# Performance work log

Measured on AMD Instinct MI355X. Metric: run time of the kernel, lower is better.

## Reference

```python
"""Interleaved hybrid diffusion / flow-matching backbone, DEPTH layers, context as an un-noised prefix.

Inputs:  x (BATCH, SEQ, D_MODEL) noisy latent tokens on a grid of width GRID_W,
         c (BATCH, D_MODEL) conditioning vector, ctx (BATCH, CTX_LEN, D_MODEL) context tokens,
         c_ctx (D_MODEL,) learned constant modulation vector for context tokens, plus all weights.
Output:  (BATCH, SEQ, D_MODEL) latent stream after the final RMSNorm.
Layer i: half-step SwiGLU -> token mixer (i mod 3) -> half-step SwiGLU, all adaLN-modulated.
Mixers: 0 = multi-head latent attention (axial 2-D rotary on the decoupled key),
        1 = grouped-query attention with q/k RMSNorm and axial 2-D rotary,
        2 = 2-D neighbourhood attention with learned relative-position bias.
"""
import jax, jax.numpy as jnp
from jax import lax

D_MODEL = 1024
BATCH = 8
SEQ = 4096
DEPTH = 4

GRID_W = 64
CTX_LEN = 256
N_MIXERS = 3
D_FF = 2816
EPS = 1e-6
Q_BLOCK = 128
ROPE_THETA = 10000.0
N_MOD = 9

A_HEADS = 8
A_NOPE = 128
A_ROPE = 64
A_V = 128
A_Q_RANK = 384
A_KV_RANK = 256

B_HEADS = 8
B_KV_HEADS = 2
B_HEAD_DIM = 128
B_GROUP = B_HEADS // B_KV_HEADS

C_HEADS = 16
C_HEAD_DIM = 64
C_WIN_ROWS = 8
C_WIN_COLS = 16

N_A_LAYERS = (DEPTH + 2) // 3
N_B_LAYERS = (DEPTH + 1) // 3
N_C_LAYERS = DEPTH // 3


def rmsnorm(x, g):
    xf = x.astype(jnp.float32)
    y = xf * lax.rsqrt(jnp.mean(xf * xf, axis=-1, keepdims=True) + EPS)
    return (y * g.astype(jnp.float32)).astype(x.dtype)


def axial_rope(rows, rot_dim):
    n = rot_dim // 4
    inv_freq = ROPE_THETA ** (-jnp.arange(n, dtype=jnp.float32) / n)
    t = jnp.arange(rows * GRID_W, dtype=jnp.int32)
    r = (t // GRID_W).astype(jnp.float32)
    col = (t % GRID_W).astype(jnp.float32)
    ang = jnp.concatenate([r[:, None] * inv_freq[None, :], col[:, None] * inv_freq[None, :]], axis=-1)
    return jnp.cos(ang), jnp.sin(ang)


def apply_rope(x, cos, sin):
    half = x.shape[-1] // 2
    xf = x.astype(jnp.float32)
    x1, x2 = xf[..., :half], xf[..., half:]
    cs, sn = cos[None, :, None, :], sin[None, :, None, :]
    return jnp.concatenate([x1 * cs - x2 * sn, x2 * cs + x1 * sn], axis=-1).astype(x.dtype)


def blocked_attention(q, k, v, scale):
    b, t, hk, g, dk = q.shape
    nb = t // Q_BLOCK
    qb = jnp.moveaxis(q.reshape(b, nb, Q_BLOCK, hk, g, dk), 1, 0)

    def one_block(qi):
        s = jnp.einsum('bqhgd,bshd->bhgqs', qi, k, preferred_element_type=jnp.float32) * scale
        p = jax.nn.softmax(s, axis=-1).astype(v.dtype)
        return jnp.einsum('bhgqs,bshd->bqhgd', p, v)

    o = lax.map(one_block, qb)
    return jnp.moveaxis(o, 0, 1).reshape(b, t, hk * g * v.shape[-1])


def half_ffn(x, g, shift, scale, gate, w13, w2):
    h = rmsnorm(x, g) * (1 + scale) + shift
    hg, hu = jnp.split(h @ w13, 2, axis=-1)
    return x + 0.5 * gate * ((jax.nn.silu(hg) * hu) @ w2)


def mla_qkv(h, w_in, q_norm_g, kv_norm_g, w_uq, w_ukv, rope, with_q):
    b, t, _ = h.shape
    if with_q:
        proj = h @ w_in
        c_q, rest = proj[..., :A_Q_RANK], proj[..., A_Q_RANK:]
    else:
        rest = h @ w_in[:, A_Q_RANK:]
    c_kv, k_r = rest[..., :A_KV_RANK], rest[..., A_KV_RANK:]
    kv = (rmsnorm(c_kv, kv_norm_g) @ w_ukv).reshape(b, t, A_HEADS, A_NOPE + A_V)
    k_nope, v = kv[..., :A_NOPE], kv[..., A_NOPE:]
    k_r = k_r[:, :, None, :]
    if rope is not None:
        k_r = apply_rope(k_r, *rope)
    k = jnp.concatenate([k_nope, jnp.broadcast_to(k_r, (b, t, A_HEADS, A_ROPE))], axis=-1)
    q = None
    if with_q:
        q = (rmsnorm(c_q, q_norm_g) @ w_uq).reshape(b, t, A_HEADS, A_NOPE + A_ROPE)
        if rope is not None:
            q = jnp.concatenate([q[..., :A_NOPE], apply_rope(q[..., A_NOPE:], *rope)], axis=-1)
    return q, k, v


def mixer_mla(h, hc, w_in, q_norm_g, kv_norm_g, w_uq, w_ukv, w_o, rope, ctx_out):
    scale = (A_NOPE + A_ROPE) ** -0.5
    q, k, v = mla_qkv(h, w_in, q_norm_g, kv_norm_g, w_uq, w_ukv, rope, True)
    qc, kc, vc = mla_qkv(hc, w_in, q_norm_g, kv_norm_g, w_uq, w_ukv, None, ctx_out)
    o_lat = blocked_attention(q[:, :, :, None], jnp.concatenate([kc, k], axis=1),
                              jnp.concatenate([vc, v], axis=1), scale) @ w_o
    o_ctx = None
    if ctx_out:
        o_ctx = blocked_attention(qc[:, :, :, None], kc, vc, scale) @ w_o
    return o_lat, o_ctx


def gqa_qkv(h, w_qkv, q_norm_g, k_norm_g, rope, with_q):
    b, t, _ = h.shape
    qw = B_HEADS * B_HEAD_DIM
    kw = B_KV_HEADS * B_HEAD_DIM
    if with_q:
        proj = h @ w_qkv
        q, rest = proj[..., :qw], proj[..., qw:]
    else:
        rest = h @ w_qkv[:, qw:]
    k = rmsnorm(rest[..., :kw].reshape(b, t, B_KV_HEADS, B_HEAD_DIM), k_norm_g)
    v = rest[..., kw:].reshape(b, t, B_KV_HEADS, B_HEAD_DIM)
    if rope is not None:
        k = apply_rope(k, *rope)
    if with_q:
        q = rmsnorm(q.reshape(b, t, B_HEADS, B_HEAD_DIM), q_norm_g)
        if rope is not None:
            q = apply_rope(q, *rope)
        q = q.reshape(b, t, B_KV_HEADS, B_GROUP, B_HEAD_DIM)
    else:
        q = None
    return q, k, v


def mixer_gqa(h, hc, w_qkv, q_norm_g, k_norm_g, w_o, rope, ctx_out):
    scale = B_HEAD_DIM ** -0.5
    q, k, v = gqa_qkv(h, w_qkv, q_norm_g, k_norm_g, rope, True)
    qc, kc, vc = gqa_qkv(hc, w_qkv, q_norm_g, k_norm_g, None, ctx_out)
    o_lat = blocked_attention(q, jnp.concatenate([kc, k], axis=1),
                              jnp.concatenate([vc, v], axis=1), scale) @ w_o
    o_ctx = None
    if ctx_out:
        o_ctx = blocked_attention(qc, kc, vc, scale) @ w_o
    return o_lat, o_ctx


def mixer_neighbourhood(h, hc, w_qkv, rpb, w_o, ctx_out):
    b, t, _ = h.shape
    rows = t // GRID_W
    kr = min(C_WIN_ROWS, rows)
    hd = C_HEADS * C_HEAD_DIM
    scale = C_HEAD_DIM ** -0.5
    proj = h @ w_qkv
    qg = proj[..., :hd].reshape(b, rows, GRID_W, C_HEADS, C_HEAD_DIM)
    kg = proj[..., hd:2 * hd].reshape(b, rows, GRID_W, C_HEADS, C_HEAD_DIM)
    vg = proj[..., 2 * hd:].reshape(b, rows, GRID_W, C_HEADS, C_HEAD_DIM)
    tc = hc.shape[1]
    if ctx_out:
        pc = hc @ w_qkv
        qc = pc[..., :hd].reshape(b, tc, C_HEADS, C_HEAD_DIM)
        pc = pc[..., hd:]
    else:
        pc = hc @ w_qkv[:, hd:]
    kc = pc[..., :hd].reshape(b, tc, C_HEADS, C_HEAD_DIM)
    vc = pc[..., hd:].reshape(b, tc, C_HEADS, C_HEAD_DIM)

    cols = jnp.arange(GRID_W, dtype=jnp.int32)
    col_start = jnp.clip(cols - C_WIN_COLS // 2, 0, GRID_W - C_WIN_COLS)
    col_idx = col_start[:, None] + jnp.arange(C_WIN_COLS, dtype=jnp.int32)[None, :]
    col_off = col_idx - cols[:, None] + (C_WIN_COLS - 1)

    def one_row(r):
        r0 = jnp.clip(r - kr // 2, 0, rows - kr)
        k_rows = lax.dynamic_slice_in_dim(kg, r0, kr, axis=1)
        v_rows = lax.dynamic_slice_in_dim(vg, r0, kr, axis=1)
        k_win = k_rows[:, :, col_idx]
        v_win = v_rows[:, :, col_idx]
        q_r = lax.dynamic_index_in_dim(qg, r, axis=1, keepdims=False)
        s_loc = jnp.einsum('bqhd,bkqwhd->bhqkw', q_r, k_win, preferred_element_type=jnp.float32) * scale
        row_off = r0 + jnp.arange(kr, dtype=jnp.int32) - r + (C_WIN_ROWS - 1)
        bias = rpb[:, row_off[:, None, None], col_off[None, :, :]]
        s_loc = s_loc + jnp.transpose(bias, (0, 2, 1, 3)).astype(jnp.float32)[None]
        s_ctx = jnp.einsum('bqhd,bchd->bhqc', q_r, kc, preferred_element_type=jnp.float32) * scale
        s = jnp.concatenate([s_ctx, s_loc.reshape(b, C_HEADS, GRID_W, kr * C_WIN_COLS)], axis=-1)
        p = jax.nn.softmax(s, axis=-1).astype(vg.dtype)
        p_ctx = p[..., :tc]
        p_loc = p[..., tc:].reshape(b, C_HEADS, GRID_W, kr, C_WIN_COLS)
        return (jnp.einsum('bhqc,bchd->bqhd', p_ctx, vc)
                + jnp.einsum('bhqkw,bkqwhd->bqhd', p_loc, v_win))

    o = lax.map(one_row, jnp.arange(rows, dtype=jnp.int32))
    o_lat = jnp.moveaxis(o, 0, 1).reshape(b, t, hd) @ w_o
    o_ctx = None
    if ctx_out:
        o_ctx = blocked_attention(qc[:, :, :, None], kc, vc, scale) @ w_o
    return o_lat, o_ctx


def _dense(k, shape, fan_in, gain=1.0):
    return jax.random.normal(k, shape, jnp.float32) * (gain * fan_in ** -0.5)


def _gain(k, shape):
    return 1.0 + 0.02 * jax.random.normal(k, shape, jnp.float32)


def setup_inputs(seed: int = 0) -> dict:
    key = jax.random.key(seed)
    ks = jax.random.split(key, 32)
    D = D_MODEL
    return {
        'x': jax.random.normal(ks[0], (BATCH, SEQ, D), jnp.float32),
        'c': jax.random.normal(ks[1], (BATCH, D), jnp.float32),
        'ctx': jax.random.normal(ks[2], (BATCH, CTX_LEN, D), jnp.float32),
        'c_ctx': jax.random.normal(ks[3], (D,), jnp.float32),
        'norm_g': _gain(ks[4], (DEPTH, 3, D)),
        'w_mod': _dense(ks[5], (DEPTH, D, N_MOD * D), D, 0.5),
        'b_mod': 0.02 * jax.random.normal(ks[6], (DEPTH, N_MOD * D), jnp.float32),
        'ffn1_w13': _dense(ks[7], (DEPTH, D, 2 * D_FF), D),
        'ffn1_w2': _dense(ks[8], (DEPTH, D_FF, D), D_FF),
        'ffn2_w13': _dense(ks[9], (DEPTH, D, 2 * D_FF), D),
        'ffn2_w2': _dense(ks[10], (DEPTH, D_FF, D), D_FF),
        'a_w_in': _dense(ks[11], (N_A_LAYERS, D, A_Q_RANK + A_KV_RANK + A_ROPE), D),
        'a_q_norm': _gain(ks[12], (N_A_LAYERS, A_Q_RANK)),
        'a_kv_norm': _gain(ks[13], (N_A_LAYERS, A_KV_RANK)),
        'a_w_uq': _dense(ks[14], (N_A_LAYERS, A_Q_RANK, A_HEADS * (A_NOPE + A_ROPE)), A_Q_RANK),
        'a_w_ukv': _dense(ks[15], (N_A_LAYERS, A_KV_RANK, A_HEADS * (A_NOPE + A_V)), A_KV_RANK),
        'a_w_o': _dense(ks[16], (N_A_LAYERS, A_HEADS * A_V, D), A_HEADS * A_V),
        'b_w_qkv': _dense(ks[17], (N_B_LAYERS, D, (B_HEADS + 2 * B_KV_HEADS) * B_HEAD_DIM), D),
        'b_q_norm': _gain(ks[18], (N_B_LAYERS, B_HEAD_DIM)),
        'b_k_norm': _gain(ks[19], (N_B_LAYERS, B_HEAD_DIM)),
        'b_w_o': _dense(ks[20], (N_B_LAYERS, B_HEADS * B_HEAD_DIM, D), B_HEADS * B_HEAD_DIM),
        'c_w_qkv': _dense(ks[21], (N_C_LAYERS, D, 3 * C_HEADS * C_HEAD_DIM), D),
        'c_rpb': 0.1 * jax.random.normal(ks[22], (N_C_LAYERS, C_HEADS, 2 * C_WIN_ROWS - 1, 2 * C_WIN_COLS - 1), jnp.float32),
        'c_w_o': _dense(ks[23], (N_C_LAYERS, C_HEADS * C_HEAD_DIM, D), C_HEADS * C_HEAD_DIM),
        'final_norm_g': _gain(ks[24], (D,)),
    }


def reference(x, c, ctx, c_ctx, norm_g, w_mod, b_mod, ffn1_w13, ffn1_w2, ffn2_w13, ffn2_w2,
              a_w_in, a_q_norm, a_kv_norm, a_w_uq, a_w_ukv, a_w_o,
              b_w_qkv, b_q_norm, b_k_norm, b_w_o,
              c_w_qkv, c_rpb, c_w_o, final_norm_g):
    rows = x.shape[1] // GRID_W
    rope_a = axial_rope(rows, A_ROPE)
    rope_b = axial_rope(rows, B_HEAD_DIM)
    xc = ctx
    sc = jax.nn.silu(c)[:, None, :]
    scc = jax.nn.silu(c_ctx)
    for i in range(DEPTH):
        ctx_out = i < DEPTH - 1
        m = jnp.split(sc @ w_mod[i] + b_mod[i], N_MOD, axis=-1)
        mc = jnp.split(scc @ w_mod[i] + b_mod[i], N_MOD, axis=-1)
        x = half_ffn(x, norm_g[i, 0], m[0], m[1], m[2], ffn1_w13[i], ffn1_w2[i])
        xc = half_ffn(xc, norm_g[i, 0], mc[0], mc[1], mc[2], ffn1_w13[i], ffn1_w2[i])
        h = rmsnorm(x, norm_g[i, 1]) * (1 + m[4]) + m[3]
        hc = rmsnorm(xc, norm_g[i, 1]) * (1 + mc[4]) + mc[3]
        kind, j = i % N_MIXERS, i // N_MIXERS
        if kind == 0:
            o, oc = mixer_mla(h, hc, a_w_in[j], a_q_norm[j], a_kv_norm[j], a_w_uq[j], a_w_ukv[j], a_w_o[j], rope_a, ctx_out)
        elif kind == 1:
            o, oc = mixer_gqa(h, hc, b_w_qkv[j], b_q_norm[j], b_k_norm[j], b_w_o[j], rope_b, ctx_out)
        else:
            o, oc = mixer_neighbourhood(h, hc, c_w_qkv[j], c_rpb[j], c_w_o[j], ctx_out)
        x = x + m[5] * o
        x = half_ffn(x, norm_g[i, 2], m[6], m[7], m[8], ffn2_w13[i], ffn2_w2[i])
        if ctx_out:
            xc = xc + mc[5] * oc
            xc = half_ffn(xc, norm_g[i, 2], mc[6], mc[7], mc[8], ffn2_w13[i], ffn2_w2[i])
    return rmsnorm(x, final_norm_g)
```

## Files before the change

kernel.hip:

```cpp
#include <hip/hip_runtime.h>
#include <hip/hip_bf16.h>
#include <hip/hip_cooperative_groups.h>
#include <cstdio>
#include <cstdint>
namespace cg = cooperative_groups;
namespace pg8 {
#define PG8_LAS __attribute__((address_space(3)))
typedef unsigned short bf16_t;
typedef short bf16x8 __attribute__((ext_vector_type(8)));
typedef float f32x4 __attribute__((ext_vector_type(4)));
typedef unsigned u32x4 __attribute__((ext_vector_type(4)));
constexpr int BM = 256, BK = 64, HALF = 128, HTB = HALF * BK * 2  , STAGE_BYTES = 8 * HTB, NXCD = 8, WGM = 8;

__host__ __device__ __forceinline__ int lds_byte(int r, int c) { const int st = (r >> 4) * 2 + (c >> 5), rr = r & 15, cc = c & 31, ob = rr * 64 + cc * 2; return st * 1024 + (ob ^ (((ob >> 9) & 1) << 5)); }
__host__ __device__ __forceinline__ void stage_rc(int b, int& R, int& C) { const int st = b / 1024, sb = b % 1024, swz = sb ^ (((sb >> 9) & 1) << 5); R = (st >> 1) * 16 + swz / 64; C = (st & 1) * 32 + (swz % 64) / 2; }
__host__ __device__ __forceinline__ int perm32(int rho) { const int n = rho >> 4, i = rho & 15; return 8 * (i >> 2) + 4 * n + (i & 3); }

struct Unit { int pm, pn; };
struct Gemm { const bf16_t* A; const bf16_t* Bt; int M, N, K; };

struct StaticOrder {
    int nM, nN, nwg, G, c;
    __host__ __device__ void init(int M, int N, int G_, int c_) { nM = M / BM; nN = N / BM; nwg = nM * nN; G = G_; c = c_; }
    __host__ __device__ bool next(int i, Unit& u) const {
        const long L = (long)i * G + c; if (L >= nwg) return false;
        int wgid = (int)L; { const int q = nwg / NXCD, r = nwg % NXCD, xcd = wgid % NXCD, off = wgid / NXCD; wgid = (xcd < r ? xcd * (q + 1) : r * (q + 1) + (xcd - r) * q) + off; }
        const int nig = WGM * nN, gid = wgid / nig, fm = gid * WGM, gsz = (nM - fm) < WGM ? (nM - fm) : WGM;
        u.pm = fm + ((wgid % nig) % gsz); u.pn = (wgid % nig) / gsz; return true;
    }
    __device__ __forceinline__ void a_ready(const Unit&) const {}
    __device__ __forceinline__ void done(const Unit&) const {}
};

__device__ __forceinline__ unsigned cvt_pk_bf16(float lo, float hi) { unsigned r; asm volatile("v_cvt_pk_bf16_f32 %0, %1, %2" : "=v"(r) : "v"(lo), "v"(hi)); return r; }
typedef float f32x2 __attribute__((ext_vector_type(2)));
__device__ __forceinline__ f32x2 gelu_pk(f32x2 v) {
    const f32x2 av = __builtin_elementwise_abs(v), d = av * 0.2316418882f + 1.0f;
    f32x2 t; t.x = __builtin_amdgcn_rcpf(d.x); t.y = __builtin_amdgcn_rcpf(d.y);
    f32x2 q = t * 0.5307027145f + (-0.7265760135f); q = q * t + 0.7107068705f; q = q * t + (-0.142248368f); q = q * t + 0.127414796f; q = q * t;
    const f32x2 s = (v * v) * (-0.72134752044f);
    f32x2 e; e.x = __builtin_amdgcn_exp2f(s.x); e.y = __builtin_amdgcn_exp2f(s.y);
    const f32x2 m = v * (q * e), r = v - m;
    f32x2 o; o.x = v.x < 0.f ? m.x : r.x; o.y = v.y < 0.f ? m.y : r.y; return o;
}

template <int ACT  > struct EpiBf16 {
    static constexpr bool PERM = true, AFTER_DRAIN = false; static_assert(ACT == 0 || ACT == 1, "EpiBf16: ACT is 0 (none) or 1 (gelu_pk)");
    bf16_t* O; int ldc; const float* bias; int split_cols; size_t split_stride; float scale0;
    __device__ __forceinline__ void operator()(const f32x4 (&acc)[2][2][4][2], const Unit& u, int wr, int wc, int fr, int fq) const {
        const int row0 = u.pm * BM + wr * 64 + fr; int colt = u.pn * BM; bf16_t* base = O;
        float sc = 1.f; if (split_cols) { const int t = colt / split_cols; base += (size_t)t * split_stride; colt -= t * split_cols; if (t == 0) sc = scale0; }
        const int col0 = colt + wc * 32 + 8 * fq, bcol0 = u.pn * BM + wc * 32 + 8 * fq;
        f32x4 bv[2][2];
#pragma unroll
        for (int bj = 0; bj < 2; ++bj)
#pragma unroll
            for (int n = 0; n < 2; ++n) bv[bj][n] = bias ? *(const f32x4*)(bias + bcol0 + bj * HALF + 4 * n) : (f32x4){0.f, 0.f, 0.f, 0.f};
#pragma unroll
        for (int ai = 0; ai < 2; ++ai)
#pragma unroll
            for (int m = 0; m < 4; ++m) { bf16_t* rowp = base + (size_t)(row0 + ai * HALF + m * 16) * ldc + col0;
#pragma unroll
                for (int bj = 0; bj < 2; ++bj) { f32x4 v0 = acc[ai][bj][m][0] + bv[bj][0], v1 = acc[ai][bj][m][1] + bv[bj][1];
                    if (ACT == 1) { f32x2 a = gelu_pk((f32x2){v0[0], v0[1]}), b = gelu_pk((f32x2){v0[2], v0[3]}), c = gelu_pk((f32x2){v1[0], v1[1]}), d = gelu_pk((f32x2){v1[2], v1[3]});
                        v0 = (f32x4){a.x, a.y, b.x, b.y}; v1 = (f32x4){c.x, c.y, d.x, d.y}; }
                    v0 = v0 * sc; v1 = v1 * sc; u32x4 w; w.x = cvt_pk_bf16(v0[0], v0[1]); w.y = cvt_pk_bf16(v0[2], v0[3]); w.z = cvt_pk_bf16(v1[0], v1[1]); w.w = cvt_pk_bf16(v1[2], v1[3]);
                    *(u32x4*)(rowp + bj * HALF) = w; } }
    }
};

__device__ __forceinline__ float silu_f(float g) { return g * __builtin_amdgcn_rcpf(1.0f + __builtin_amdgcn_exp2f(-1.4426950408889634f * g)); }
struct EpiSwiglu {
    static constexpr bool PERM = true, AFTER_DRAIN = false;
    bf16_t* O; int ldc;
    __device__ __forceinline__ void operator()(const f32x4 (&acc)[2][2][4][2], const Unit& u, int wr, int wc, int fr, int fq) const {
        const int row0 = u.pm * BM + wr * 64 + fr; const int col0 = u.pn * HALF + wc * 32 + 8 * fq;
#pragma unroll
        for (int ai = 0; ai < 2; ++ai)
#pragma unroll
            for (int m = 0; m < 4; ++m) { bf16_t* rowp = O + (size_t)(row0 + ai * HALF + m * 16) * ldc + col0;
                const f32x4 g0 = acc[ai][0][m][0], g1 = acc[ai][0][m][1], u0 = acc[ai][1][m][0], u1 = acc[ai][1][m][1];
                f32x4 v0, v1;
#pragma unroll
                for (int i = 0; i < 4; ++i) { v0[i] = silu_f(g0[i]) * u0[i]; v1[i] = silu_f(g1[i]) * u1[i]; }
                u32x4 w; w.x = cvt_pk_bf16(v0[0], v0[1]); w.y = cvt_pk_bf16(v0[2], v0[3]); w.z = cvt_pk_bf16(v1[0], v1[1]); w.w = cvt_pk_bf16(v1[2], v1[3]);
                *(u32x4*)rowp = w; }
    }
};
struct EpiRes {
    static constexpr bool PERM = false, AFTER_DRAIN = false;
    const float* srcL; const float* srcC; float* dstL; float* dstC; const float* gate; float f;
    __device__ __forceinline__ void operator()(const f32x4 (&acc)[2][2][4][2], const Unit& u, int wr, int wc, int fr, int fq) const {
        const int pm = u.pm; const int mb = pm < 128 ? (pm >> 4) : 8;
        const float* src = pm < 128 ? srcL + (size_t)pm * 256 * 1024 : srcC + (size_t)(pm - 128) * 256 * 1024;
        float* dst = pm < 128 ? dstL + (size_t)pm * 256 * 1024 : dstC + (size_t)(pm - 128) * 256 * 1024;
        const float* gp = gate + (size_t)mb * 9216;
        const int col0 = u.pn * BM + wc * 32 + 4 * fq;
        f32x4 gv[2][2];
#pragma unroll
        for (int bj = 0; bj < 2; ++bj)
#pragma unroll
            for (int n = 0; n < 2; ++n) gv[bj][n] = *(const f32x4*)(gp + col0 + bj * HALF + n * 16) * f;
#pragma unroll
        for (int ai = 0; ai < 2; ++ai)
#pragma unroll
            for (int m = 0; m < 4; ++m) { const int r = ai * HALF + wr * 64 + m * 16 + fr; const size_t off = (size_t)r * 1024 + col0;
#pragma unroll
                for (int bj = 0; bj < 2; ++bj)
#pragma unroll
                    for (int n = 0; n < 2; ++n) { const f32x4 b = *(const f32x4*)(src + off + bj * HALF + n * 16);
                        *(f32x4*)(dst + off + bj * HALF + n * 16) = b + gv[bj][n] * acc[ai][bj][m][n]; } }
    }
};
template <class Epi, class Sched, bool ALIGN_EPI = false, bool SP2 = false>
__device__ __forceinline__ void gemm_phase(PG8_LAS unsigned char* lds, const Gemm g, const Sched& S, const Epi& E) {
    int tid_ = threadIdx.x; asm volatile("" : "+v"(tid_)); const int tid = tid_, wid = __builtin_amdgcn_readfirstlane(tid >> 6), lane = tid & 63, wr = wid >> 2, wc = wid & 3, fr = lane & 15, fq = lane >> 4;
    const int K = g.K, nt = K / BK;
    unsigned voffA[2], voffB[2];
#pragma unroll
    for (int i = 0; i < 2; ++i) { int R, C; stage_rc(tid * 16 + i * 8192, R, C); const int Rb = Epi::PERM ? ((R & ~31) + perm32(R & 31)) : R;
        voffA[i] = (unsigned)(R * K + C) * 2u; voffB[i] = (unsigned)(Rb * K + C) * 2u; }
    const size_t kstep = (size_t)(BK * 2);
    const size_t hstep = (size_t)HALF * K * 2;
    const size_t tstep = 2 * hstep;
    const unsigned ldsw = (unsigned)wid * 1024u;
    const int aoff = lds_byte(wr * 64 + fr, fq * 8), boff = lds_byte(wc * 32 + fr, fq * 8);
#define PG8_SA(b, h) (((b) * 2 + (h)) * HTB)
#define PG8_SB(b, h) ((4 + (b) * 2 + (h)) * HTB)
#define PG8_STAGE(bufoff, gbase, voff) do { _Pragma("unroll") for (int _i = 0; _i < 2; ++_i) \
        __builtin_amdgcn_global_load_lds((const unsigned*)((const char*)(gbase) + (voff)[_i]), (PG8_LAS unsigned*)(lds + (bufoff) + ldsw + _i * 8192), 16, 0, 0); } while (0)
#define PG8_LDA(dst, b, h) do { _Pragma("unroll") for (int m = 0; m < 4; ++m) _Pragma("unroll") for (int k = 0; k < 2; ++k) dst[m][k] = *(const PG8_LAS bf16x8*)(lds + PG8_SA(b, h) + aoff + m * 2048 + k * 1024); } while (0)
#define PG8_LDB(dst, b, h) do { _Pragma("unroll") for (int n = 0; n < 2; ++n) _Pragma("unroll") for (int k = 0; k < 2; ++k) dst[n][k] = *(const PG8_LAS bf16x8*)(lds + PG8_SB(b, h) + boff + n * 2048 + k * 1024); } while (0)
#define PG8_MMA(ai, bj, At, Bt) do { __builtin_amdgcn_s_setprio(1); _Pragma("unroll") for (int m = 0; m < 4; ++m) _Pragma("unroll") for (int n = 0; n < 2; ++n) _Pragma("unroll") for (int k = 0; k < 2; ++k) \
        acc[ai][bj][m][n] = __builtin_amdgcn_mfma_f32_16x16x32_bf16(Bt[n][k], At[m][k], acc[ai][bj][m][n], 0, 0, 0); __builtin_amdgcn_s_setprio(0); } while (0)
#define PG8_WAIT_V(n) asm volatile("s_waitcnt vmcnt(" #n ")" ::: "memory")
#define PG8_WAIT_L(n) asm volatile("s_waitcnt lgkmcnt(" #n ")" ::: "memory")
#define PG8_BAR __builtin_amdgcn_s_barrier()
#define PG8_SCHED __builtin_amdgcn_sched_barrier(0)
    Unit cur, nxt; int ui = 0;
    if (!S.next(0, cur)) return;
    f32x4 acc[2][2][4][2];
#pragma unroll
    for (int a = 0; a < 2; ++a)
#pragma unroll
        for (int b = 0; b < 2; ++b)
#pragma unroll
            for (int m = 0; m < 4; ++m)
#pragma unroll
                for (int n = 0; n < 2; ++n) acc[a][b][m][n] = (f32x4){0.f, 0.f, 0.f, 0.f};
    bf16x8 At[4][2], B0[2][2], B1[2][2];
    const char* cA = (const char*)g.A + (size_t)cur.pm * tstep; const char* cB = (const char*)g.Bt + (size_t)cur.pn * tstep;
    S.a_ready(cur);
    if constexpr (SP2) {
        PG8_STAGE(PG8_SB(0, 0), cB, voffB); PG8_STAGE(PG8_SB(0, 1), cB + hstep, voffB); PG8_STAGE(PG8_SA(0, 0), cA, voffA); PG8_STAGE(PG8_SA(0, 1), cA + hstep, voffA);
        if (wr == 1) PG8_BAR;
        PG8_WAIT_V(2); PG8_BAR;
        PG8_STAGE(PG8_SB(1, 0), cB + kstep, voffB); PG8_STAGE(PG8_SA(1, 0), cA + kstep, voffA); PG8_STAGE(PG8_SB(1, 1), cB + hstep + kstep, voffB);
        PG8_WAIT_V(6); PG8_BAR;
    } else {
        PG8_STAGE(PG8_SB(0, 0), cB, voffB); PG8_STAGE(PG8_SA(0, 0), cA, voffA); PG8_STAGE(PG8_SB(0, 1), cB + hstep, voffB); PG8_STAGE(PG8_SA(0, 1), cA + hstep, voffA);
        if (wr == 1) PG8_BAR;
        PG8_WAIT_V(4); PG8_BAR;
        PG8_STAGE(PG8_SB(1, 0), cB + kstep, voffB); PG8_STAGE(PG8_SA(1, 0), cA + kstep, voffA); PG8_STAGE(PG8_SB(1, 1), cB + hstep + kstep, voffB);
        PG8_WAIT_V(6); PG8_BAR;
    }
    for (;;) {
        const bool has_next = S.next(ui + 1, nxt);
        const char* nA = has_next ? (const char*)g.A + (size_t)nxt.pm * tstep : cA; const char* nB = has_next ? (const char*)g.Bt + (size_t)nxt.pn * tstep : cB;
        for (int t = 0; t < nt; t += 2) {
            const bool last = (t == nt - 2);
            const char* a1 = cA + (size_t)(t + 1) * kstep;
            const char* a2 = last ? nA : cA + (size_t)(t + 2) * kstep; const char* b2 = last ? nB : cB + (size_t)(t + 2) * kstep;
            const char* a3 = a2 + kstep; const char* b3 = b2 + kstep;
            if (last && has_next) S.a_ready(nxt);
            if constexpr (SP2) {
            PG8_LDB(B0, 0, 0); PG8_LDB(B1, 0, 1); PG8_SCHED; PG8_LDA(At, 0, 0); PG8_STAGE(PG8_SA(1, 1), a1 + hstep, voffA);
            PG8_WAIT_V(8); PG8_WAIT_L(0); PG8_BAR; PG8_MMA(0, 0, At, B0); PG8_MMA(0, 1, At, B1); PG8_BAR; PG8_SCHED;
            PG8_LDA(At, 0, 1); PG8_STAGE(PG8_SB(0, 0), b2, voffB); PG8_STAGE(PG8_SB(0, 1), b2 + hstep, voffB); PG8_STAGE(PG8_SA(0, 0), a2, voffA);
            PG8_WAIT_V(8); PG8_WAIT_L(0); PG8_BAR; PG8_MMA(1, 0, At, B0); PG8_MMA(1, 1, At, B1); PG8_BAR; PG8_SCHED;
            PG8_LDB(B0, 1, 0); PG8_LDB(B1, 1, 1); PG8_SCHED; PG8_LDA(At, 1, 0); PG8_STAGE(PG8_SA(0, 1), a2 + hstep, voffA);
            PG8_WAIT_V(8); PG8_WAIT_L(0); PG8_BAR; PG8_MMA(0, 0, At, B0); PG8_MMA(0, 1, At, B1); PG8_BAR; PG8_SCHED;
            PG8_LDA(At, 1, 1); PG8_STAGE(PG8_SB(1, 0), b3, voffB); PG8_STAGE(PG8_SB(1, 1), b3 + hstep, voffB); PG8_STAGE(PG8_SA(1, 0), a3, voffA);
            PG8_WAIT_V(8); PG8_WAIT_L(0); PG8_BAR; PG8_MMA(1, 0, At, B0); PG8_MMA(1, 1, At, B1); PG8_BAR; PG8_SCHED;
            } else {
            PG8_LDB(B0, 0, 0); PG8_SCHED; PG8_LDA(At, 0, 0); PG8_STAGE(PG8_SA(1, 1), a1 + hstep, voffA);
            PG8_WAIT_L(8); PG8_BAR; PG8_WAIT_L(0); PG8_MMA(0, 0, At, B0); PG8_BAR; PG8_SCHED;
            PG8_LDB(B1, 0, 1); PG8_STAGE(PG8_SB(0, 0), b2, voffB);
            PG8_BAR; PG8_WAIT_L(0); PG8_MMA(0, 1, At, B1); PG8_BAR;
            PG8_LDA(At, 0, 1); PG8_STAGE(PG8_SA(0, 0), a2, voffA);
            PG8_BAR; PG8_WAIT_L(0); PG8_MMA(1, 0, At, B0); PG8_BAR; PG8_SCHED;
            PG8_STAGE(PG8_SB(0, 1), b2 + hstep, voffB);
            PG8_WAIT_V(6); PG8_BAR; PG8_MMA(1, 1, At, B1); PG8_BAR;
            PG8_LDB(B0, 1, 0); PG8_SCHED; PG8_LDA(At, 1, 0); PG8_STAGE(PG8_SA(0, 1), a2 + hstep, voffA);
            PG8_WAIT_L(8); PG8_BAR; PG8_WAIT_L(0); PG8_MMA(0, 0, At, B0); PG8_BAR; PG8_SCHED;
            PG8_LDB(B1, 1, 1); PG8_STAGE(PG8_SB(1, 0), b3, voffB);
            PG8_BAR; PG8_WAIT_L(0); PG8_MMA(0, 1, At, B1); PG8_BAR;
            PG8_LDA(At, 1, 1); PG8_STAGE(PG8_SA(1, 0), a3, voffA);
            PG8_BAR; PG8_WAIT_L(0); PG8_MMA(1, 0, At, B0); PG8_BAR; PG8_SCHED;
            PG8_STAGE(PG8_SB(1, 1), b3 + hstep, voffB);
            PG8_WAIT_V(6); PG8_BAR; PG8_MMA(1, 1, At, B1); PG8_BAR;
            }
        }
        if constexpr (ALIGN_EPI) { if (wr == 0) PG8_BAR; }
        if constexpr (!Epi::AFTER_DRAIN) { E(acc, cur, wr, wc, fr, fq); S.done(cur); }
        if (!has_next) break;
#pragma unroll
        for (int a = 0; a < 2; ++a)
#pragma unroll
            for (int b = 0; b < 2; ++b)
#pragma unroll
                for (int m = 0; m < 4; ++m)
#pragma unroll
                    for (int n = 0; n < 2; ++n) acc[a][b][m][n] = (f32x4){0.f, 0.f, 0.f, 0.f};
        cur = nxt; cA = nA; cB = nB; ++ui;
        if constexpr (ALIGN_EPI) { if (wr == 1) PG8_BAR; }
    }
    PG8_WAIT_V(0);
    if constexpr (!ALIGN_EPI) { if (wr == 0) PG8_BAR; }
    PG8_BAR;
    if constexpr (Epi::AFTER_DRAIN) { E.fused(acc, cur, wr, wc, fr, fq, lds, wid, lane); S.done(cur); }
#undef PG8_SA
#undef PG8_SB
#undef PG8_STAGE
#undef PG8_LDA
#undef PG8_LDB
#undef PG8_MMA
#undef PG8_WAIT_V
#undef PG8_WAIT_L
#undef PG8_BAR
#undef PG8_SCHED
}
}

namespace att {
typedef unsigned short bf16_t;
using bf16x8 = __attribute__((ext_vector_type(8))) short;
using s16x4  = __attribute__((ext_vector_type(4))) short;
using f32x16 = __attribute__((ext_vector_type(16))) float;
using u32x4  = __attribute__((ext_vector_type(4))) unsigned;
#define SBAR() __builtin_amdgcn_sched_barrier(0)
__device__ __forceinline__ int crow(int r, int hi) { return (r & 3) + 8 * (r >> 2) + 4 * hi; }
__device__ __forceinline__ unsigned cvtpk(float lo, float hi) { unsigned r; asm volatile("v_cvt_pk_bf16_f32 %0, %1, %2" : "=v"(r) : "v"(lo), "v"(hi)); return r; }
__device__ __forceinline__ bf16x8 ld8(const bf16_t* p) { return *reinterpret_cast<const bf16x8*>(p); }
__device__ __forceinline__ unsigned short f2bf1(float f) { unsigned u = __builtin_bit_cast(unsigned, f); return (unsigned short)((u + 0x7fffu + ((u >> 16) & 1u)) >> 16); }

struct AUnit {
  const bf16_t* q;
  const bf16_t* k1c; const bf16_t* k1l;
  const bf16_t* k2c; const bf16_t* k2l;
  const bf16_t* vc; const bf16_t* vl;
  bf16_t* o;
  int nt, nctx; float C;
  int R0, klo; const float* rpb;
};

__device__ __forceinline__ void partialSM(f32x16& p0, f32x16& p1, float& m_reg, float& mn, float& alpha, const float C, const float thr) {
  float pmax = p0[0];
#pragma unroll
  for (int r = 1; r < 16; ++r) pmax = fmaxf(pmax, p0[r]);
#pragma unroll
  for (int r = 0; r < 16; ++r) pmax = fmaxf(pmax, p1[r]);
  { auto rr = __builtin_amdgcn_permlane32_swap(__float_as_uint(pmax), __float_as_uint(pmax), false, false);
    pmax = fmaxf(__uint_as_float(rr[0]), __uint_as_float(rr[1])); }
  if (__builtin_expect(__all(pmax - m_reg <= thr), 1)) { mn = m_reg; alpha = 1.f; }
  else { mn = fmaxf(m_reg, pmax); alpha = __builtin_amdgcn_exp2f((m_reg - mn) * C); m_reg = mn; }
  float mnC = -mn * C;
#pragma unroll
  for (int r = 0; r < 16; ++r) p0[r] = fmaf(p0[r], C, mnC);
#pragma unroll
  for (int r = 0; r < 16; ++r) p1[r] = fmaf(p1[r], C, mnC);
#pragma unroll
  for (int r = 0; r < 16; ++r) p0[r] = __builtin_amdgcn_exp2f(p0[r]);
}
__device__ __forceinline__ void finishSM(f32x16& p0, f32x16& p1, float alpha, float& l_reg, bf16x8& pa0, bf16x8& pa1, bf16x8& pa2, bf16x8& pa3) {
#pragma unroll
  for (int r = 0; r < 16; ++r) p1[r] = __builtin_amdgcn_exp2f(p1[r]);
  float ps = 0;
#pragma unroll
  for (int r = 0; r < 16; ++r) ps += p0[r];
#pragma unroll
  for (int r = 0; r < 16; ++r) ps += p1[r];
  { auto rr = __builtin_amdgcn_permlane32_swap(__float_as_uint(ps), __float_as_uint(ps), false, false);
    ps = __uint_as_float(rr[0]) + __uint_as_float(rr[1]); }
  l_reg = l_reg * alpha + ps;
#define PK4(P, BASE, OUT) do { unsigned a0 = cvtpk(P[BASE + 0], P[BASE + 1]), a1 = cvtpk(P[BASE + 2], P[BASE + 3]);   \
    unsigned b0 = cvtpk(P[BASE + 4], P[BASE + 5]), b1 = cvtpk(P[BASE + 6], P[BASE + 7]);                              \
    auto r0 = __builtin_amdgcn_permlane32_swap(a0, b0, false, false); auto r1 = __builtin_amdgcn_permlane32_swap(a1, b1, false, false); \
    u32x4 w = {r0[0], r1[0], r0[1], r1[1]}; OUT = *reinterpret_cast<bf16x8*>(&w); } while (0)
  PK4(p0, 0, pa0); PK4(p0, 8, pa1); PK4(p1, 0, pa2); PK4(p1, 8, pa3);
#undef PK4
}
template <int DK> __device__ __forceinline__ int kswz(int row, int colB) { return row * (DK * 2) + (colB ^ ((row & 7) << 4)); }
template <int DK> __device__ __forceinline__ void qkt(f32x16& p0, f32x16& p1, const char* Ks, const bf16x8* qr, const char* qlds, int r32, int hi) {
  p0 = f32x16{}; p1 = f32x16{};
#pragma unroll
  for (int d0 = 0; d0 < DK / 16; ++d0) { int cb = (d0 * 16 + hi * 8) * 2;
    bf16x8 b0 = *reinterpret_cast<const bf16x8*>(Ks + kswz<DK>(r32, cb));
    bf16x8 b1 = *reinterpret_cast<const bf16x8*>(Ks + kswz<DK>(32 + r32, cb));
    bf16x8 qf;
    if (DK == 192 && d0 >= 8) qf = *reinterpret_cast<const bf16x8*>(qlds + (d0 - 8) * 1024); else qf = qr[d0 < 8 ? d0 : 0];
    p0 = __builtin_amdgcn_mfma_f32_32x32x16_bf16(b0, qf, p0, 0, 0, 0);
    p1 = __builtin_amdgcn_mfma_f32_32x32x16_bf16(b1, qf, p1, 0, 0, 0); }
}
template <int DV> __device__ __forceinline__ int v_st(int k, int c) { const int kk = (k & ~0xC) | ((k & 4) << 1) | ((k & 8) >> 1); return ((kk >> 3) * (DV / 32) + (c >> 5)) * 512 + ((kk & 7) * 32 + (c & 31)) * 2; }
__device__ __forceinline__ int v_rd_base(int lane) { return ((lane & 3) << 3) | (((lane >> 2) & 3) << 6) | (((lane >> 4) & 1) << 5) | (((lane >> 5) & 1) << 8); }
template <int DV> constexpr int v_rd_off(int d0, int ks, int half) { return d0 * 512 + ks * (2 * (DV / 32) * 512) + half * ((DV / 32) * 512); }
template <int OFF> __device__ __forceinline__ s16x4 tr_read(int vb) {
  s16x4 r; asm volatile("ds_read_b64_tr_b16 %0, %1 offset:%2" : "=&v"(r) : "v"(vb), "i"(OFF) : "memory"); return r;
}
template <int D0, int DV> __device__ __forceinline__ void pv_one(f32x16& od, int vb, bf16x8 pa0, bf16x8 pa1, bf16x8 pa2, bf16x8 pa3) {
  const s16x4 l0 = tr_read<v_rd_off<DV>(D0, 0, 0)>(vb), h0 = tr_read<v_rd_off<DV>(D0, 0, 1)>(vb), l1 = tr_read<v_rd_off<DV>(D0, 1, 0)>(vb), h1 = tr_read<v_rd_off<DV>(D0, 1, 1)>(vb);
  const s16x4 l2 = tr_read<v_rd_off<DV>(D0, 2, 0)>(vb), h2 = tr_read<v_rd_off<DV>(D0, 2, 1)>(vb), l3 = tr_read<v_rd_off<DV>(D0, 3, 0)>(vb), h3 = tr_read<v_rd_off<DV>(D0, 3, 1)>(vb);
  asm volatile("s_waitcnt lgkmcnt(0)" ::: "memory"); SBAR();
#define PK(L, H) (bf16x8){L[0], L[1], L[2], L[3], H[0], H[1], H[2], H[3]}
  od = __builtin_amdgcn_mfma_f32_32x32x16_bf16(pa0, PK(l0, h0), od, 0, 0, 0);
  od = __builtin_amdgcn_mfma_f32_32x32x16_bf16(pa1, PK(l1, h1), od, 0, 0, 0);
  od = __builtin_amdgcn_mfma_f32_32x32x16_bf16(pa2, PK(l2, h2), od, 0, 0, 0);
  od = __builtin_amdgcn_mfma_f32_32x32x16_bf16(pa3, PK(l3, h3), od, 0, 0, 0);
#undef PK
}
template <int DV> __device__ __forceinline__ void pv_all(f32x16* o, int vb, bf16x8 pa0, bf16x8 pa1, bf16x8 pa2, bf16x8 pa3) {
  pv_one<0, DV>(o[0], vb, pa0, pa1, pa2, pa3); pv_one<1, DV>(o[1], vb, pa0, pa1, pa2, pa3);
  if constexpr (DV == 128) { pv_one<2, DV>(o[2], vb, pa0, pa1, pa2, pa3); pv_one<3, DV>(o[3], vb, pa0, pa1, pa2, pa3); }
}
__device__ __forceinline__ void nb_mask(f32x16& p0, f32x16& p1, bool rowok, int tbase, int cs, int hi, const float* T) {
#pragma unroll
  for (int r = 0; r < 16; ++r) { const int kc = crow(r, hi);
    const bool in0 = rowok && kc >= cs && kc < cs + 16; const float b0 = T[tbase + kc]; p0[r] = in0 ? p0[r] + b0 : -1e30f;
    const int kc1 = kc + 32;
    const bool in1 = rowok && kc1 >= cs && kc1 < cs + 16; const float b1 = T[tbase + kc1]; p1[r] = in1 ? p1[r] + b1 : -1e30f; }
}

template <int DK, int DV> constexpr int attn_lds_bytes() { return 2 * 64 * DV * 2 + 2 * 64 * DK * 2 + 2048 + 15 * 128 * 4; }

template <int DK, int DV, int MODE, int SD, int LDQ, int LDK1, int LDK2, int LDV, int LDO>
__device__ __forceinline__ void attn_unit(const AUnit& u, char* lds) {
  constexpr int KBYT = 64 * DK * 2, VBYT = 64 * DV * 2, ND = DK / 16, NO = DV / 32;
  constexpr int OFF_WS = 2 * VBYT + 2 * KBYT, OFF_T = OFF_WS + 2048, OFF_Q = OFF_T + 15 * 128 * 4, NDR = ND > 8 ? 8 : ND;
  constexpr int NLD = (DK == 192 ? 3 : (DK == 128 ? 2 : 1)) + (DV == 128 ? 2 : 1);
  int tid_ = threadIdx.x; asm volatile("" : "+v"(tid_)); const int tid = tid_, wid = __builtin_amdgcn_readfirstlane(tid >> 6), lane = tid & 63, r32 = lane & 31, hi = lane >> 5;
  char* V_lds = lds; char* K_lds = lds + 2 * VBYT;
  float* wsf = (float*)(lds + OFF_WS) + wid * 64; float* li_l = wsf; float* al_l = wsf + 32;
  float* T = (float*)(lds + OFF_T);
  __syncthreads();
  int qrow = 0, qcol = 0, r0w = 0, cs = 0;
  if constexpr (MODE == 1) {
    if (u.nt > u.nctx) { for (int e = tid; e < 15 * 128; e += 512) { const int ro = e >> 7, d = (e & 127) - 64; T[e] = (d >= -15 && d <= 15) ? 8.0f * u.rpb[ro * 31 + d + 15] : 0.f; } }
    qrow = u.R0 + (wid >> 1); qcol = (wid & 1) * 32 + r32;
    r0w = qrow - 4; r0w = r0w < 0 ? 0 : (r0w > 56 ? 56 : r0w);
    cs = qcol - 8; cs = cs < 0 ? 0 : (cs > 48 ? 48 : cs);
  }
  const float C = u.C, thr = 8.0f * 1.4426950408889634f / C;
  float m_reg = -1e30f, l_reg = 0; f32x16 o[NO] = {}; bf16x8 qr[NDR];
  char* qlds = lds + OFF_Q + wid * 4096 + lane * 16;
  const bf16_t* Qw = u.q + (unsigned)((wid * 32 + r32) * LDQ + hi * 8);
#pragma unroll
  for (int d0 = 0; d0 < NDR; ++d0) qr[d0] = ld8(Qw + d0 * 16);
  if constexpr (DK == 192) {
#pragma unroll
    for (int d0 = 0; d0 < 4; ++d0) *reinterpret_cast<bf16x8*>(qlds + d0 * 1024) = ld8(Qw + (8 + d0) * 16); }
  const int sr = tid >> 4, sc = (tid & 15) * 8, sr6 = tid >> 3, sc6 = (tid & 7) * 8;
  const unsigned kof = (DK >= 128 ? (unsigned)(sr * LDK1 + sc) : (unsigned)(sr6 * LDK1 + sc6)) * 2u, k2of = (unsigned)(sr6 * LDK2 + sc6) * 2u, vof = (DV == 128 ? (unsigned)(sr * LDV + sc) : (unsigned)(sr6 * LDV + sc6)) * 2u;
  const int vb0 = (int)(uintptr_t)V_lds + v_rd_base(lane);
  struct { bf16x8 k0, k1, k2, v0, v1; } st[SD];
#define TILEP(bc, bl, ld, j) ((const char*)((j) < u.nctx ? (bc) + (long)(j) * 64 * (ld) : (bl) + (long)((j) - u.nctx) * 64 * (ld)))
#define LDB(base, off) (*reinterpret_cast<const bf16x8*>((base) + (off)))
#define SLOAD(i, j) do { const char* kp_ = TILEP(u.k1c, u.k1l, LDK1, j); const char* vp_ = TILEP(u.vc, u.vl, LDV, j); \
    if constexpr (DK >= 128) { st[i].k0 = LDB(kp_, kof); st[i].k1 = LDB(kp_ + 32 * LDK1 * 2, kof); } \
    if constexpr (DK == 192) { const char* k2_ = TILEP(u.k2c, u.k2l, LDK2, j); st[i].k2 = LDB(k2_, k2of); } \
    if constexpr (DK == 64) { st[i].k0 = LDB(kp_, kof); } \
    if constexpr (DV == 128) { st[i].v0 = LDB(vp_, vof); st[i].v1 = LDB(vp_ + 32 * LDV * 2, vof); } \
    else { st[i].v0 = LDB(vp_, vof); } } while (0)
#define SWRITE(b, i) do { \
    if constexpr (DV == 128) { *(bf16x8*)(V_lds + (b) * VBYT + v_st<DV>(sr, sc)) = st[i].v0; *(bf16x8*)(V_lds + (b) * VBYT + v_st<DV>(32 + sr, sc)) = st[i].v1; } \
    else { *(bf16x8*)(V_lds + (b) * VBYT + v_st<DV>(sr6, sc6)) = st[i].v0; } \
    if constexpr (DK >= 128) { *(bf16x8*)(K_lds + (b) * KBYT + kswz<DK>(sr, sc * 2)) = st[i].k0; *(bf16x8*)(K_lds + (b) * KBYT + kswz<DK>(32 + sr, sc * 2)) = st[i].k1; } \
    if constexpr (DK == 192) { *(bf16x8*)(K_lds + (b) * KBYT + kswz<DK>(sr6, 256 + sc6 * 2)) = st[i].k2; } \
    if constexpr (DK == 64) { *(bf16x8*)(K_lds + (b) * KBYT + kswz<DK>(sr6, sc6 * 2)) = st[i].k0; } } while (0)
#define SWAIT() do { if constexpr (SD == 2 && NLD == 4) asm volatile("s_waitcnt vmcnt(4)" ::: "memory"); else if constexpr (SD == 2 && NLD == 2) asm volatile("s_waitcnt vmcnt(2)" ::: "memory"); \
    else asm volatile("s_waitcnt vmcnt(0)" ::: "memory"); } while (0)
#define RESC(a) do { if (__any((a) < 1.f)) { if (hi == 0) al_l[r32] = (a); asm volatile("s_waitcnt lgkmcnt(0)" ::: "memory"); \
    _Pragma("unroll") for (int d = 0; d < NO; ++d) _Pragma("unroll") for (int r = 0; r < 16; ++r) o[d][r] *= al_l[crow(r, hi)]; } } while (0)
#define MASK(P0, P1, j) do { if constexpr (MODE == 1) { if ((j) >= u.nctx) { const int krow_ = u.klo + (j) - u.nctx; const bool rowok_ = krow_ >= r0w && krow_ < r0w + 8; \
    int dr_ = krow_ - qrow + 7; dr_ = dr_ < 0 ? 0 : (dr_ > 14 ? 14 : dr_); nb_mask(P0, P1, rowok_, dr_ * 128 + 64 - qcol, cs, hi, T); } } } while (0)
  f32x16 pA0, pA1, pB0, pB1; float mnA, mnB, alA, alB; bf16x8 pa0, pa1, pa2, pa3; const int NT = u.nt;
  constexpr int SE = 0, SO = SD - 1;
  SLOAD(SE, 0); asm volatile("s_waitcnt vmcnt(0)" ::: "memory"); SWRITE(0, SE); __syncthreads();
  qkt<DK>(pA0, pA1, K_lds, qr, qlds, r32, hi); MASK(pA0, pA1, 0); partialSM(pA0, pA1, m_reg, mnA, alA, C, thr);
  SLOAD(SO, 1); if constexpr (SD == 2) { if (2 < NT) SLOAD(SE, 2); }
  SWAIT(); SWRITE(1, SO); __syncthreads();
  for (int j = 1; j + 1 < NT; j += 2) {
    SBAR(); qkt<DK>(pB0, pB1, K_lds + KBYT, qr, qlds, r32, hi); MASK(pB0, pB1, j);
    finishSM(pA0, pA1, alA, l_reg, pa0, pa1, pa2, pa3); SBAR();
    SLOAD(SO, j + SD); SBAR();
    pv_all<DV>(o, vb0, pa0, pa1, pa2, pa3); partialSM(pB0, pB1, m_reg, mnB, alB, C, thr);
    __syncthreads(); SWAIT(); SWRITE(0, SE);
    RESC(alB); __syncthreads();
    SBAR(); qkt<DK>(pA0, pA1, K_lds, qr, qlds, r32, hi); MASK(pA0, pA1, j + 1);
    finishSM(pB0, pB1, alB, l_reg, pa0, pa1, pa2, pa3); SBAR();
    if (SD == 1 || j + 3 < NT) SLOAD(SE, j + 1 + SD); SBAR();
    pv_all<DV>(o, vb0 + VBYT, pa0, pa1, pa2, pa3); partialSM(pA0, pA1, m_reg, mnA, alA, C, thr);
    __syncthreads(); SWAIT(); SWRITE(1, SO);
    RESC(alA); __syncthreads();
  }
  SBAR(); qkt<DK>(pB0, pB1, K_lds + KBYT, qr, qlds, r32, hi); MASK(pB0, pB1, NT - 1);
  finishSM(pA0, pA1, alA, l_reg, pa0, pa1, pa2, pa3); SBAR();
  pv_all<DV>(o, vb0, pa0, pa1, pa2, pa3); partialSM(pB0, pB1, m_reg, mnB, alB, C, thr);
  __syncthreads(); RESC(alB);
  finishSM(pB0, pB1, alB, l_reg, pa0, pa1, pa2, pa3); SBAR();
  pv_all<DV>(o, vb0 + VBYT, pa0, pa1, pa2, pa3);
  if (hi == 0) li_l[r32] = l_reg; asm volatile("s_waitcnt lgkmcnt(0)" ::: "memory");
  float rli[16];
#pragma unroll
  for (int r = 0; r < 16; ++r) rli[r] = __builtin_amdgcn_rcpf(li_l[crow(r, hi)]);
  bf16_t* Ow = u.o + (long)(wid * 32) * LDO;
#pragma unroll
  for (int r = 0; r < 16; ++r) { const int orow = crow(r, hi);
#pragma unroll
    for (int d0 = 0; d0 < NO; ++d0) Ow[orow * LDO + d0 * 32 + r32] = f2bf1(o[d0][r] * rli[r]); }
#undef TILEP
#undef LDB
#undef SLOAD
#undef SWRITE
#undef SWAIT
#undef RESC
#undef MASK
}
#undef SBAR
}
#ifndef EN
#define EN 127
#endif
#ifndef AEN
#define AEN 7
#endif

#define LAS __attribute__((address_space(3)))
typedef unsigned short bf16_t;
typedef float f32x4 __attribute__((ext_vector_type(4)));
typedef unsigned u32x4v __attribute__((ext_vector_type(4)));
typedef unsigned u32x2v __attribute__((ext_vector_type(2)));

constexpr int DM = 1024, NB = 8, SEQ = 4096, ML = NB * SEQ, CTXL = 256, MC = NB * CTXL, MT = ML + MC, DFF = 2816, DEPTH = 4;
constexpr float EPS = 1e-6f;
constexpr float LOG2_THETA = 13.287712379549449f;
constexpr size_t MiB = 1u << 20;
constexpr size_t WS_MOD = 1 * MiB, WS_XC = 4 * MiB, WS_W = 12 * MiB, WS_XN = 172 * MiB, WS_TMP = 240 * MiB, WS_END = 530 * MiB;
constexpr size_t W_LAYER = 17301504, W_13A = 0, W_2A = 5767168, W_13B = 8650752, W_2B = 14417920;
constexpr size_t W_MX = 69206016, W_ASZ = 2949120, W_A_IN = 0, W_A_UQ = 786432, W_A_UKV = 1376256, W_A_O = 1900544;
constexpr size_t W_MXB = W_MX + 2 * W_ASZ, W_B_QKV = 0, W_B_O = 1572864;
constexpr size_t W_MXC = W_MXB + 2621440, W_C_QKV = 0, W_C_O = 3145728;
static_assert(W_MXC + 4194304 == 81920000 && WS_W + 81920000ull * 2 <= WS_XN, "weight map");
constexpr size_t T_ACT = 0;
constexpr size_t T_AQ = 0, T_ACQN = 102 * MiB, T_ACKVN = 128 * MiB, T_AKR = 146 * MiB, T_AKV = 152 * MiB, T_APROJ = 152 * MiB;
constexpr size_t T_PROJ = 0;
static_assert(WS_TMP + T_AKV + (size_t)MT * 2048 * 2 <= WS_END && WS_TMP + (size_t)MT * 3072 * 2 <= WS_END, "tmp map");
constexpr int LDS_BYTES = 147456;

struct KP { const float* in[25]; float* out; unsigned char* ws; };

__device__ __forceinline__ unsigned f2bf(float f) { unsigned u = __builtin_bit_cast(unsigned, f); return (u + 0x7fffu + ((u >> 16) & 1u)) >> 16; }
__device__ __forceinline__ unsigned pk2(float lo, float hi) { return f2bf(lo) | (f2bf(hi) << 16); }
__device__ __forceinline__ float bf2f(unsigned short b) { return __builtin_bit_cast(float, (unsigned)b << 16); }
__device__ __forceinline__ float bflo(unsigned w) { return __builtin_bit_cast(float, w << 16); }
__device__ __forceinline__ float bfhi(unsigned w) { return __builtin_bit_cast(float, w & 0xffff0000u); }
__device__ __forceinline__ float wave_sum(float v) {
#pragma unroll
    for (int o = 1; o < 64; o <<= 1) v += __shfl_xor(v, o);
    return v;
}
#define LDS_WAIT() asm volatile("s_waitcnt lgkmcnt(0)" ::: "memory")

__device__ __forceinline__ void transpose_item(const float* W, int K, int N, bf16_t* WT, int mode, LAS float* scr, int item, int lane) {
    const int nblk = N / 32, kb = item / nblk, nb = item % nblk, k0 = 64 * kb, n0 = 32 * nb;
    int drow0 = n0;
    if (mode == 1) drow0 = n0 < DFF ? ((n0 >> 7) * 256 + (n0 & 127)) : (((n0 - DFF) >> 7) * 256 + 128 + ((n0 - DFF) & 127));
#pragma unroll 8
    for (int i = 0; i < 32; ++i) { const int kk = 2 * i + (lane >> 5); scr[kk * 33 + (lane & 31)] = W[(size_t)(k0 + kk) * N + n0 + (lane & 31)]; }
    LDS_WAIT(); asm volatile("" ::: "memory");
    const int c = lane & 7;
#pragma unroll
    for (int j = 0; j < 4; ++j) { const int n = (lane >> 3) + 8 * j; const LAS float* s = scr + (8 * c) * 33 + n;
        u32x4v o; o.x = pk2(s[0 * 33], s[1 * 33]); o.y = pk2(s[2 * 33], s[3 * 33]); o.z = pk2(s[4 * 33], s[5 * 33]); o.w = pk2(s[6 * 33], s[7 * 33]);
        *(u32x4v*)(WT + (size_t)(drow0 + n) * K + k0 + 8 * c) = o; }
    LDS_WAIT(); asm volatile("" ::: "memory");
}
__device__ __forceinline__ void cvt_job(const KP& p, bf16_t* Wb, int job, const float*& src, int& K, int& N, bf16_t*& dst, int& mode) {
    mode = 0;
    if (job < 16) { const int l = job >> 2, t = job & 3; bf16_t* lb = Wb + (size_t)l * W_LAYER;
        if (t == 0)      { src = p.in[7]  + (size_t)l * 1024 * 5632; K = 1024; N = 5632; dst = lb + W_13A; mode = 1; }
        else if (t == 1) { src = p.in[8]  + (size_t)l * 2816 * 1024; K = 2816; N = 1024; dst = lb + W_2A; }
        else if (t == 2) { src = p.in[9]  + (size_t)l * 1024 * 5632; K = 1024; N = 5632; dst = lb + W_13B; mode = 1; }
        else             { src = p.in[10] + (size_t)l * 2816 * 1024; K = 2816; N = 1024; dst = lb + W_2B; }
    } else if (job < 24) { const int a = job - 16, j = a >> 2, t = a & 3; bf16_t* mb = Wb + W_MX + (size_t)j * W_ASZ;
        if (t == 0)      { src = p.in[11] + (size_t)j * 1024 * 704;  K = 1024; N = 704;  dst = mb + W_A_IN; }
        else if (t == 1) { src = p.in[14] + (size_t)j * 384 * 1536;  K = 384;  N = 1536; dst = mb + W_A_UQ; }
        else if (t == 2) { src = p.in[15] + (size_t)j * 256 * 2048;  K = 256;  N = 2048; dst = mb + W_A_UKV; }
        else             { src = p.in[16] + (size_t)j * 1024 * 1024; K = 1024; N = 1024; dst = mb + W_A_O; }
    } else if (job == 24) { src = p.in[17]; K = 1024; N = 1536; dst = Wb + W_MXB + W_B_QKV; }
    else if (job == 25)   { src = p.in[20]; K = 1024; N = 1024; dst = Wb + W_MXB + W_B_O; }
    else if (job == 26)   { src = p.in[21]; K = 1024; N = 3072; dst = Wb + W_MXC + W_C_QKV; }
    else                  { src = p.in[23]; K = 1024; N = 1024; dst = Wb + W_MXC + W_C_O; }
}
__device__ __forceinline__ void prologue_phase(const KP& p, LAS unsigned char* lds, int tid, int lane, int wave, int G) {
    bf16_t* Wb = (bf16_t*)(p.ws + WS_W);
    {
        LAS float* sv = (LAS float*)lds;
        LAS float* red = (LAS float*)(lds + 40960);
        const float* c = p.in[1]; const float* cc = p.in[3];
        for (int e = tid; e < 9 * 1024; e += 512) { const float x = e < 8192 ? c[e] : cc[e - 8192]; sv[e] = x / (1.0f + __expf(-x)); }
        __syncthreads();
        float* MOD = (float*)(p.ws + WS_MOD);
        const int cg4 = tid & 31, ks = tid >> 5;
        for (int item = blockIdx.x; item < 288; item += G) {
            const int colg = item * 128, l = colg / 9216, n0 = colg % 9216;
            const float* wp = p.in[5] + ((size_t)l * 1024 + ks * 64) * 9216 + n0 + cg4 * 4;
            f32x4 acc[9];
#pragma unroll
            for (int j = 0; j < 9; ++j) acc[j] = (f32x4){0.f, 0.f, 0.f, 0.f};
#pragma unroll 4
            for (int k = 0; k < 64; ++k) { const f32x4 w = *(const f32x4*)(wp + (size_t)k * 9216);
#pragma unroll
                for (int j = 0; j < 9; ++j) acc[j] += w * sv[j * 1024 + ks * 64 + k]; }
#pragma unroll
            for (int j = 0; j < 9; ++j) *(LAS f32x4*)(red + (ks * 9 + j) * 128 + cg4 * 4) = acc[j];
            __syncthreads();
            for (int e = tid; e < 9 * 128; e += 512) { const int j = e >> 7, cidx = e & 127; float s = p.in[6][(size_t)l * 9216 + n0 + cidx];
#pragma unroll
                for (int q = 0; q < 16; ++q) s += red[(q * 9 + j) * 128 + cidx];
                MOD[((size_t)l * 9 + j) * 9216 + n0 + cidx] = s; }
            __syncthreads();
        }
    }
    __syncthreads();
    {
        LAS float* scr = (LAS float*)(lds + wave * 16384);
        const int gw = blockIdx.x * 8 + wave, NGW = G * 8;
        int base = 0;
        for (int job = 0; job < 28; ++job) {
            const float* src; int K, N, mode; bf16_t* dst;
            cvt_job(p, Wb, job, src, K, N, dst, mode);
            const int nitems = (K / 64) * (N / 32);
            int first = gw - base; if (first < 0) first += NGW;
            for (int it = first; it < nitems; it += NGW) transpose_item(src, K, N, dst, mode, scr, it, lane);
            base = (base + nitems) % NGW;
        }
        for (int e = blockIdx.x * 512 + tid; e < 2 * 64 * 1024 / 8; e += G * 512) { const int j = e / 8192, r = e % 8192;
            *(u32x4v*)(Wb + W_MX + (size_t)j * W_ASZ + W_A_IN + (size_t)704 * 1024 + (size_t)r * 8) = (u32x4v){0u, 0u, 0u, 0u}; }
    }
}

__device__ __forceinline__ void norm_phase(const float* xL, const float* xC, const float* g, const float* shift, const float* scale, bf16_t* XN, int gw, int NGW, int lane) {
    for (int row = gw; row < MT; row += NGW) {
        const int mb = row < ML ? (row >> 12) : 8;
        const float* xr = row < ML ? xL + (size_t)row * DM : xC + (size_t)(row - ML) * DM;
        f32x4 v[4]; float ss = 0.f;
#pragma unroll
        for (int j = 0; j < 4; ++j) { v[j] = *(const f32x4*)(xr + (lane + 64 * j) * 4); ss += (v[j].x * v[j].x + v[j].y * v[j].y) + (v[j].z * v[j].z + v[j].w * v[j].w); }
        const float rstd = __builtin_amdgcn_rsqf(wave_sum(ss) * (1.0f / DM) + EPS);
        const float* sh = shift + (size_t)mb * 9216; const float* sc = scale + (size_t)mb * 9216;
#pragma unroll
        for (int j = 0; j < 4; ++j) { const int col = (lane + 64 * j) * 4;
            const f32x4 gg = *(const f32x4*)(g + col), s1 = *(const f32x4*)(sc + col), s0 = *(const f32x4*)(sh + col);
            const f32x4 y = (v[j] * rstd) * gg * (s1 + 1.0f) + s0;
            u32x2v w; w.x = pk2(y.x, y.y); w.y = pk2(y.z, y.w);
            *(u32x2v*)(XN + (size_t)row * DM + col) = w; }
    }
}
__device__ __forceinline__ void final_norm_phase(float* x, const float* g, int gw, int NGW, int lane) {
    for (int row = gw; row < ML; row += NGW) {
        float* xr = x + (size_t)row * DM;
        f32x4 v[4]; float ss = 0.f;
#pragma unroll
        for (int j = 0; j < 4; ++j) { v[j] = *(const f32x4*)(xr + (lane + 64 * j) * 4); ss += (v[j].x * v[j].x + v[j].y * v[j].y) + (v[j].z * v[j].z + v[j].w * v[j].w); }
        const float rstd = __builtin_amdgcn_rsqf(wave_sum(ss) * (1.0f / DM) + EPS);
#pragma unroll
        for (int j = 0; j < 4; ++j) { const int col = (lane + 64 * j) * 4; const f32x4 gg = *(const f32x4*)(g + col);
            *(f32x4*)(xr + col) = (v[j] * rstd) * gg; }
    }
}
__device__ __forceinline__ void mla_norm_phase(const bf16_t* PROJ, const float* gq, const float* gkv, bf16_t* CQN, bf16_t* CKVN, bf16_t* KR, int gw, int NGW, int lane) {
    const int pidx = lane & 31;
    const float invf = __builtin_amdgcn_exp2f(-(float)(pidx & 15) * (LOG2_THETA / 16.0f));
    for (int row = gw; row < MT; row += NGW) {
        const bf16_t* pr = PROJ + (size_t)row * 768;
        unsigned q[3]; float ss = 0.f;
#pragma unroll
        for (int i = 0; i < 3; ++i) { q[i] = *(const unsigned*)(pr + lane * 2 + 128 * i); const float a = bflo(q[i]), b = bfhi(q[i]); ss += a * a + b * b; }
        const u32x2v kv = *(const u32x2v*)(pr + 384 + lane * 4);
        const float k0 = bflo(kv.x), k1 = bfhi(kv.x), k2 = bflo(kv.y), k3 = bfhi(kv.y);
        float s2 = (k0 * k0 + k1 * k1) + (k2 * k2 + k3 * k3);
        const float xr = bf2f(pr[640 + lane]);
        const float rq = __builtin_amdgcn_rsqf(wave_sum(ss) * (1.0f / 384.0f) + EPS);
        const float rkv = __builtin_amdgcn_rsqf(wave_sum(s2) * (1.0f / 256.0f) + EPS);
#pragma unroll
        for (int i = 0; i < 3; ++i) { const int col = lane * 2 + 128 * i;
            *(unsigned*)(CQN + (size_t)row * 384 + col) = pk2(bflo(q[i]) * rq * gq[col], bfhi(q[i]) * rq * gq[col + 1]); }
        { const int col = lane * 4; const f32x4 gg = *(const f32x4*)(gkv + col);
          u32x2v w; w.x = pk2(k0 * rkv * gg.x, k1 * rkv * gg.y); w.y = pk2(k2 * rkv * gg.z, k3 * rkv * gg.w);
          *(u32x2v*)(CKVN + (size_t)row * 256 + col) = w; }
        float outv = xr;
        const float other = __shfl_xor(xr, 32);
        if (row < ML) { const int t = row & 4095; const float pos = (float)(pidx < 16 ? (t >> 6) : (t & 63)); const float ang = pos * invf;
            const float cs = __cosf(ang), sn = __sinf(ang);
            outv = lane < 32 ? (xr * cs - other * sn) : (xr * cs + other * sn); }
        KR[(size_t)row * 64 + lane] = (bf16_t)f2bf(outv);
    }
}
__device__ __forceinline__ void mla_qrope_phase(bf16_t* Q, int gw, int NGW, int lane) {
    const int head = lane >> 3, sub = lane & 7;
    float invf[4];
#pragma unroll
    for (int i = 0; i < 4; ++i) invf[i] = __builtin_amdgcn_exp2f(-(float)((sub * 4 + i) & 15) * (LOG2_THETA / 16.0f));
    for (int row = gw; row < ML; row += NGW) {
        bf16_t* qp = Q + (size_t)row * 1536 + head * 192 + 128 + sub * 4;
        const u32x2v a = *(const u32x2v*)qp, b = *(const u32x2v*)(qp + 32);
        const float x1[4] = {bflo(a.x), bfhi(a.x), bflo(a.y), bfhi(a.y)}, x2[4] = {bflo(b.x), bfhi(b.x), bflo(b.y), bfhi(b.y)};
        const int t = row & 4095; const float pos = (float)(sub < 4 ? (t >> 6) : (t & 63));
        float o1[4], o2[4];
#pragma unroll
        for (int i = 0; i < 4; ++i) { const float ang = pos * invf[i]; const float cs = __cosf(ang), sn = __sinf(ang);
            o1[i] = x1[i] * cs - x2[i] * sn; o2[i] = x2[i] * cs + x1[i] * sn; }
        u32x2v w1, w2; w1.x = pk2(o1[0], o1[1]); w1.y = pk2(o1[2], o1[3]); w2.x = pk2(o2[0], o2[1]); w2.y = pk2(o2[2], o2[3]);
        *(u32x2v*)qp = w1; *(u32x2v*)(qp + 32) = w2;
    }
}
__device__ __forceinline__ void gqa_normrope_phase(bf16_t* PROJ, const float* gq, const float* gk, int gw, int NGW, int lane) {
    const float invf = __builtin_amdgcn_exp2f(-(float)(lane & 31) * (LOG2_THETA / 32.0f));
    for (int row = gw; row < MT; row += NGW) {
        bf16_t* pr = PROJ + (size_t)row * 1536;
        const bool lat = row < ML; const int t = row & 4095; const float pos = (float)(lane < 32 ? (t >> 6) : (t & 63));
        const float ang = pos * invf; const float cs = lat ? __cosf(ang) : 1.0f, sn = lat ? __sinf(ang) : 0.0f;
#pragma unroll 2
        for (int hh = 0; hh < 10; ++hh) {
            bf16_t* hp = pr + hh * 128; const float* g = hh < 8 ? gq : gk;
            const float x1 = bf2f(hp[lane]), x2 = bf2f(hp[64 + lane]);
            const float rstd = __builtin_amdgcn_rsqf(wave_sum(x1 * x1 + x2 * x2) * (1.0f / 128.0f) + EPS);
            const float y1 = x1 * rstd * g[lane], y2 = x2 * rstd * g[64 + lane];
            hp[lane] = (bf16_t)f2bf(y1 * cs - y2 * sn); hp[64 + lane] = (bf16_t)f2bf(y2 * cs + y1 * sn);
        }
    }
}

__device__ __forceinline__ void attn_phase(int kind, const KP& p, int jm, char* lds, int G) {
    unsigned char* ws = p.ws; bf16_t* XN = (bf16_t*)(ws + WS_XN);
    const int bid = blockIdx.x;
#if AEN & 1
    if (kind == 0) {
        const bf16_t* Q = (const bf16_t*)(ws + WS_TMP + T_AQ); const bf16_t* KV = (const bf16_t*)(ws + WS_TMP + T_AKV); const bf16_t* KR = (const bf16_t*)(ws + WS_TMP + T_AKR);
        const int nlat = 1024, ntot = nlat + 64;
        for (int uidx = bid; uidx < ntot; uidx += G) {
            att::AUnit u; int b, h; size_t qrow;
            if (uidx < nlat) { const int rnd = uidx / G, xcd = bid & 7, slot = bid >> 3; const int pair = rnd * 16 + xcd * 2 + (slot >> 4); b = pair >> 3; h = pair & 7; qrow = (size_t)b * SEQ + (size_t)(slot & 15) * 256; u.nt = 68; }
            else { const int c = uidx - nlat; b = c >> 3; h = c & 7; qrow = (size_t)ML + (size_t)b * CTXL; u.nt = 4; }
            const size_t crow0 = (size_t)ML + (size_t)b * CTXL, lrow0 = (size_t)b * SEQ;
            u.q = Q + qrow * 1536 + h * 192;
            u.k1c = KV + crow0 * 2048 + h * 256; u.k1l = KV + lrow0 * 2048 + h * 256;
            u.k2c = KR + crow0 * 64; u.k2l = KR + lrow0 * 64;
            u.vc = u.k1c + 128; u.vl = u.k1l + 128;
            u.o = XN + qrow * 1024 + h * 128; u.nctx = 4; u.C = 0.07216878364870322f * 1.4426950408889634f;
            u.R0 = 0; u.klo = 0; u.rpb = nullptr;
            att::attn_unit<192, 128, 0, 1, 1536, 2048, 64, 2048, 1024>(u, lds);
        }
    }
#endif
#if AEN & 2
    if (kind == 1) {
        const bf16_t* PR = (const bf16_t*)(ws + WS_TMP + T_PROJ);
        const int nlat = 1024, ntot = nlat + 64;
        for (int uidx = bid; uidx < ntot; uidx += G) {
            att::AUnit u; int b, h; size_t qrow;
            if (uidx < nlat) { const int rnd = uidx / G, xcd = bid & 7, slot = bid >> 3; const int pair = rnd * 16 + xcd * 2 + (slot >> 4); b = pair >> 3; h = pair & 7; qrow = (size_t)b * SEQ + (size_t)(slot & 15) * 256; u.nt = 68; }
            else { const int c = uidx - nlat; b = c >> 3; h = c & 7; qrow = (size_t)ML + (size_t)b * CTXL; u.nt = 4; }
            const int kvh = h >> 2;
            const size_t crow0 = (size_t)ML + (size_t)b * CTXL, lrow0 = (size_t)b * SEQ;
            u.q = PR + qrow * 1536 + h * 128;
            u.k1c = PR + crow0 * 1536 + 1024 + kvh * 128; u.k1l = PR + lrow0 * 1536 + 1024 + kvh * 128;
            u.k2c = nullptr; u.k2l = nullptr;
            u.vc = u.k1c + 256; u.vl = u.k1l + 256;
            u.o = XN + qrow * 1024 + h * 128; u.nctx = 4; u.C = 0.08838834764831845f * 1.4426950408889634f;
            u.R0 = 0; u.klo = 0; u.rpb = nullptr;
            att::attn_unit<128, 128, 0, 2, 1536, 1536, 64, 1536, 1024>(u, lds);
        }
    }
#endif
#if AEN & 4
    if (kind == 2) {
        const bf16_t* PR = (const bf16_t*)(ws + WS_TMP + T_PROJ);
        const float* rpb = p.in[22] + (size_t)jm * 16 * 15 * 31;
        const int nlat = 2048, ntot = nlat + 128;
        for (int uidx = bid; uidx < ntot; uidx += G) {
            att::AUnit u; int b, h; size_t qrow; u.R0 = 0; u.klo = 0;
            if (uidx < nlat) { const int rnd = uidx / G, xcd = bid & 7, slot = bid >> 3; const int pair = rnd * 16 + xcd * 2 + (slot >> 4); b = pair >> 4; h = pair & 15;
                const int R0 = (slot & 15) * 4; qrow = (size_t)b * SEQ + (size_t)R0 * 64;
                int klo = R0 - 4; klo = klo < 0 ? 0 : (klo > 56 ? 56 : klo);
                int khi = R0 - 1; khi = khi < 0 ? 0 : (khi > 56 ? 56 : khi); khi += 7;
                if (((khi - klo + 1) & 1) != 0) { if (khi < 63) ++khi; else --klo; }
                u.R0 = R0; u.klo = klo; u.nt = 4 + (khi - klo + 1); }
            else { const int c = uidx - nlat; b = c >> 4; h = c & 15; qrow = (size_t)ML + (size_t)b * CTXL; u.nt = 4; }
            const size_t crow0 = (size_t)ML + (size_t)b * CTXL, lrow0 = (size_t)b * SEQ + (size_t)u.klo * 64;
            u.q = PR + qrow * 3072 + h * 64;
            u.k1c = PR + crow0 * 3072 + 1024 + h * 64; u.k1l = PR + lrow0 * 3072 + 1024 + h * 64;
            u.k2c = nullptr; u.k2l = nullptr;
            u.vc = u.k1c + 1024; u.vl = u.k1l + 1024;
            u.o = XN + qrow * 1024 + h * 64; u.nctx = 4; u.C = 0.125f * 1.4426950408889634f;
            u.rpb = rpb + (size_t)h * 15 * 31;
            att::attn_unit<64, 64, 1, 2, 3072, 3072, 64, 3072, 1024>(u, lds);
        }
    }
#endif
}

enum { T_SKIP = 0, T_NORM, T_UP, T_RES, T_PLAIN, T_ELT_A1, T_ELT_A2, T_ELT_B, T_ATTN };

__global__ void __launch_bounds__(512, 2) fwd_mega(KP p, int ph_lo, int ph_hi) {
    extern __shared__ __attribute__((aligned(16))) unsigned char lds_raw[];
    cg::grid_group grid = cg::this_grid();
    LAS unsigned char* lds = (LAS unsigned char*)lds_raw;
    const int G = gridDim.x, NGW = G * 8;
    unsigned char* ws = p.ws;
    bf16_t* Wb = (bf16_t*)(ws + WS_W); bf16_t* XN = (bf16_t*)(ws + WS_XN); float* XC = (float*)(ws + WS_XC); float* MOD = (float*)(ws + WS_MOD);
    unsigned char* tmp = ws + WS_TMP;
    int phase = 0;
#define SEAM() do { ++phase; if (phase > ph_lo && phase < ph_hi) grid.sync(); } while (0)
#define ACTIVE() (phase >= ph_lo && phase < ph_hi)
#if EN & 64
    if (ACTIVE()) { int tl_ = threadIdx.x; asm volatile("" : "+v"(tl_)); prologue_phase(p, lds, tl_, tl_ & 63, __builtin_amdgcn_readfirstlane(tl_ >> 6), G); }
#endif
    SEAM();
    for (int l = 0; l < DEPTH; ++l) {
        const int kind = l % 3, jm = l / 3;
        const float* modl = MOD + (size_t)l * 9 * 9216;
        bf16_t* WL = Wb + (size_t)l * W_LAYER;
        for (int s = 0; s < 13; ++s) {
            int type;
            switch (s) {
            case 0: case 3: case 10: type = T_NORM; break;
            case 1: case 11: type = T_UP; break;
            case 2: case 9: case 12: type = T_RES; break;
            case 4: type = T_PLAIN; break;
            case 5: type = kind == 0 ? T_ELT_A1 : (kind == 1 ? T_ELT_B : T_SKIP); break;
            case 6: type = kind == 0 ? T_PLAIN : T_SKIP; break;
            case 7: type = kind == 0 ? T_ELT_A2 : T_SKIP; break;
            default: type = T_ATTN; break;
            }
            if (type == T_SKIP) continue;
            if (ACTIVE()) {
                int tl_ = threadIdx.x; asm volatile("" : "+v"(tl_)); const int lane = tl_ & 63; const int gw = blockIdx.x * 8 + __builtin_amdgcn_readfirstlane(tl_ >> 6);
                const bool first = (l == 0 && s <= 2);
                const float* xsL = first ? p.in[0] : p.out; const float* xsC = first ? p.in[2] : XC;
                switch (type) {
#if EN & 1
                case T_NORM: { const int which = s == 0 ? 0 : (s == 3 ? 1 : 2);
                    norm_phase(xsL, xsC, p.in[4] + (size_t)(l * 3 + which) * DM, modl + (3 * which) * DM, modl + (3 * which + 1) * DM, XN, gw, NGW, lane); } break;
#endif
#if EN & 2
                case T_UP: { pg8::Gemm g{XN, WL + (s == 1 ? W_13A : W_13B), MT, 2 * DFF, DM}; pg8::StaticOrder S; S.init(MT, 2 * DFF, G, (int)blockIdx.x);
                    pg8::EpiSwiglu E{(bf16_t*)(tmp + T_ACT), DFF};
                    pg8::gemm_phase<pg8::EpiSwiglu, pg8::StaticOrder, true, true>(lds, g, S, E); } break;
#endif
#if EN & 4
                case T_RES: { const bf16_t* gA; const bf16_t* gB; int gK; const float* gate; float gf;
                    if (s == 9) { gA = XN; gK = 1024; gate = modl + 5 * DM; gf = 1.0f;
                        gB = kind == 0 ? Wb + W_MX + (size_t)jm * W_ASZ + W_A_O : (kind == 1 ? Wb + W_MXB + W_B_O : Wb + W_MXC + W_C_O); }
                    else { gA = (const bf16_t*)(tmp + T_ACT); gK = DFF; gf = 0.5f; gate = modl + (s == 2 ? 2 : 8) * DM; gB = WL + (s == 2 ? W_2A : W_2B); }
                    pg8::Gemm g{gA, gB, MT, DM, gK}; pg8::StaticOrder S; S.init(MT, DM, G, (int)blockIdx.x);
                    pg8::EpiRes E{xsL, xsC, p.out, XC, gate, gf};
                    pg8::gemm_phase<pg8::EpiRes, pg8::StaticOrder, true, true>(lds, g, S, E); } break;
#endif
#if EN & 8
                case T_PLAIN: {
                    const int ngem = s == 6 ? 2 : 1;
                    for (int gi = 0; gi < ngem; ++gi) {
                        const bf16_t* gA; const bf16_t* gB; int gN, gK; bf16_t* gO;
                        if (s == 4) { gA = XN; gK = 1024;
                            if (kind == 0)      { gB = Wb + W_MX + (size_t)jm * W_ASZ + W_A_IN; gN = 768; gO = (bf16_t*)(tmp + T_APROJ); }
                            else if (kind == 1) { gB = Wb + W_MXB + W_B_QKV; gN = 1536; gO = (bf16_t*)(tmp + T_PROJ); }
                            else                { gB = Wb + W_MXC + W_C_QKV; gN = 3072; gO = (bf16_t*)(tmp + T_PROJ); } }
                        else if (gi == 0) { gA = (const bf16_t*)(tmp + T_ACQN); gB = Wb + W_MX + (size_t)jm * W_ASZ + W_A_UQ; gN = 1536; gK = 384; gO = (bf16_t*)(tmp + T_AQ); }
                        else { gA = (const bf16_t*)(tmp + T_ACKVN); gB = Wb + W_MX + (size_t)jm * W_ASZ + W_A_UKV; gN = 2048; gK = 256; gO = (bf16_t*)(tmp + T_AKV); }
                        pg8::Gemm g{gA, gB, MT, gN, gK}; pg8::StaticOrder S; S.init(MT, gN, G, (int)blockIdx.x);
                        pg8::EpiBf16<0> E{gO, gN, nullptr, 0, 0, 1.f};
                        pg8::gemm_phase<pg8::EpiBf16<0>, pg8::StaticOrder, true, true>(lds, g, S, E);
                        __syncthreads();
                    } } break;
#endif
#if EN & 16
                case T_ELT_A1: mla_norm_phase((const bf16_t*)(tmp + T_APROJ), p.in[12] + (size_t)jm * 384, p.in[13] + (size_t)jm * 256,
                                              (bf16_t*)(tmp + T_ACQN), (bf16_t*)(tmp + T_ACKVN), (bf16_t*)(tmp + T_AKR), gw, NGW, lane); break;
                case T_ELT_A2: mla_qrope_phase((bf16_t*)(tmp + T_AQ), gw, NGW, lane); break;
                case T_ELT_B: gqa_normrope_phase((bf16_t*)(tmp + T_PROJ), p.in[18] + (size_t)jm * 128, p.in[19] + (size_t)jm * 128, gw, NGW, lane); break;
#endif
#if EN & 32
                case T_ATTN: attn_phase(kind, p, jm, (char*)lds_raw, G); break;
#endif
                default: break;
                }
            }
            SEAM();
        }
    }
    if (ACTIVE()) { int tl_ = threadIdx.x; asm volatile("" : "+v"(tl_)); final_norm_phase(p.out, p.in[24], blockIdx.x * 8 + __builtin_amdgcn_readfirstlane(tl_ >> 6), NGW, tl_ & 63); }
#undef SEAM
#undef ACTIVE
}

extern "C" void kernel_launch(void* const* d_in, const int* in_sizes, int n_in, void* d_out, int out_size, void* d_ws, size_t ws_size, hipStream_t stream) {
    static int grid = 0;
    if (grid == 0) {
        if (n_in != 25 || out_size != ML * DM || ws_size < WS_END) { fprintf(stderr, "kernel_launch: unexpected shapes: n_in %d out %d ws %zu (need %zu)\n", n_in, out_size, ws_size, (size_t)WS_END); grid = -1; return; }
        int dev = 0, cus = 0, per_cu = 0;
        hipGetDevice(&dev); hipDeviceGetAttribute(&cus, hipDeviceAttributeMultiprocessorCount, dev);
        if (hipFuncSetAttribute((const void*)fwd_mega, hipFuncAttributeMaxDynamicSharedMemorySize, LDS_BYTES) != hipSuccess) { fprintf(stderr, "kernel_launch: hipFuncSetAttribute failed\n"); grid = -1; return; }
        if (hipOccupancyMaxActiveBlocksPerMultiprocessor(&per_cu, (const void*)fwd_mega, 512, LDS_BYTES) != hipSuccess || per_cu < 1) { fprintf(stderr, "kernel_launch: occupancy query says %d\n", per_cu); per_cu = 1; }
        (void)hipGetLastError();
        grid = cus;
        fprintf(stderr, "kernel_launch: grid %d (cus %d, per_cu %d)\n", grid, cus, per_cu);
    }
    if (grid < 0) return;
    KP p{};
    for (int i = 0; i < 25; ++i) p.in[i] = (const float*)d_in[i];
    p.out = (float*)d_out; p.ws = (unsigned char*)d_ws;
#ifndef N_LAUNCH_SPLIT
    int lo = 0, hi = 1 << 30;
    void* args[] = {&p, &lo, &hi};
    hipError_t e = hipLaunchCooperativeKernel((const void*)fwd_mega, dim3(grid), dim3(512), args, LDS_BYTES, stream);
    if (e != hipSuccess) fprintf(stderr, "cooperative launch failed: %s (grid %d)\n", hipGetErrorString(e), grid);
#else
    const int nph = 2 + DEPTH * 13;
    for (int ph = 0; ph < nph; ++ph) { int lo = ph, hi = ph + 1; void* args[] = {&p, &lo, &hi};
        hipError_t e = hipLaunchCooperativeKernel((const void*)fwd_mega, dim3(grid), dim3(512), args, LDS_BYTES, stream);
        if (e != hipSuccess) { fprintf(stderr, "launch %d failed: %s\n", ph, hipGetErrorString(e)); break; } }
#endif
}
```

Before: 10.45 ms.

## Fold RMSNorm and adaLN modulation into GEMM epilogues, drop separate norm phases

Removes the standalone norm phases. The residual epilogue now accumulates row sum-of-squares with atomics and writes the gain-scaled bf16 activations directly. The up-projection and QKV GEMM epilogues apply rstd plus a precomputed shift@W bias, which a new pre-phase derives with small GEMVs over the modulation vectors. This saves full read/write passes over activations and grid syncs, at the cost of atomics, extra epilogue loads and some numerics reordering. It also adds split-K scheduling scaffolding and replay macros, both disabled by default.

```diff
diff --git a/kernel.hip b/kernel.hip
--- a/kernel.hip
+++ b/kernel.hip
@@ -4,29 +4,62 @@
 #include <cstdio>
 #include <cstdint>
 namespace cg = cooperative_groups;
+typedef unsigned short bf16_t;
+constexpr int DM = 1024, NB = 8, SEQ = 4096, ML = NB * SEQ, CTXL = 256, MC = NB * CTXL, MT = ML + MC, DFF = 2816, DEPTH = 4;
+constexpr float EPS = 1e-6f;
+constexpr float LOG2_THETA = 13.287712379549449f;
+constexpr size_t MiB = 1u << 20;
+constexpr size_t WS_MOD = 1 * MiB, WS_SS = 3 * MiB, WS_GM = 5 * MiB, WS_SWUP = 6 * MiB, WS_SWPR = 8 * MiB, WS_XC = 9 * MiB, WS_W = 17 * MiB, WS_XN = 174 * MiB, WS_TMP = 242 * MiB, WS_END = 532 * MiB;
+constexpr size_t T_XG2 = 188 * MiB;
+constexpr size_t W_LAYER = 17301504, W_13A = 0, W_2A = 5767168, W_13B = 8650752, W_2B = 14417920;
+constexpr size_t W_MX = 69206016, W_ASZ = 2949120, W_A_IN = 0, W_A_UQ = 786432, W_A_UKV = 1376256, W_A_O = 1900544;
+constexpr size_t W_MXB = W_MX + 2 * W_ASZ, W_B_QKV = 0, W_B_O = 1572864;
+constexpr size_t W_MXC = W_MXB + 2621440, W_C_QKV = 0, W_C_O = 3145728;
+static_assert(W_MXC + 4194304 == 81920000 && WS_W + 81920000ull * 2 <= WS_XN, "weight map");
+constexpr size_t T_ACT = 0;
+constexpr size_t T_AQ = 0, T_ACQN = 102 * MiB, T_ACKVN = 128 * MiB, T_AKR = 146 * MiB, T_AKV = 152 * MiB, T_APROJ = 152 * MiB;
+constexpr size_t T_PROJ = 0;
+static_assert(WS_TMP + T_AKV + (size_t)MT * 2048 * 2 <= WS_END && WS_TMP + (size_t)MT * 3072 * 2 <= WS_END, "tmp map");
+constexpr int LDS_BYTES = 147456;
+
+struct KP { const float* in[25]; float* out; unsigned char* ws; };
+
+
+#define KARGS() ({ const __attribute__((address_space(4))) KP* kp_ = (const __attribute__((address_space(4))) KP*)__builtin_amdgcn_kernarg_segment_ptr(); asm volatile("" : "+s"(kp_)); kp_; })
 namespace pg8 {
 #define PG8_LAS __attribute__((address_space(3)))
 typedef unsigned short bf16_t;
 typedef short bf16x8 __attribute__((ext_vector_type(8)));
 typedef float f32x4 __attribute__((ext_vector_type(4)));
 typedef unsigned u32x4 __attribute__((ext_vector_type(4)));
+typedef unsigned u32x2 __attribute__((ext_vector_type(2)));
 constexpr int BM = 256, BK = 64, HALF = 128, HTB = HALF * BK * 2  , STAGE_BYTES = 8 * HTB, NXCD = 8, WGM = 8;
 
 __host__ __device__ __forceinline__ int lds_byte(int r, int c) { const int st = (r >> 4) * 2 + (c >> 5), rr = r & 15, cc = c & 31, ob = rr * 64 + cc * 2; return st * 1024 + (ob ^ (((ob >> 9) & 1) << 5)); }
 __host__ __device__ __forceinline__ void stage_rc(int b, int& R, int& C) { const int st = b / 1024, sb = b % 1024, swz = sb ^ (((sb >> 9) & 1) << 5); R = (st >> 1) * 16 + swz / 64; C = (st & 1) * 32 + (swz % 64) / 2; }
 __host__ __device__ __forceinline__ int perm32(int rho) { const int n = rho >> 4, i = rho & 15; return 8 * (i >> 2) + 4 * n + (i & 3); }
 
-struct Unit { int pm, pn; };
+struct Unit { int pm, pn, kt0, nt, part; };
 struct Gemm { const bf16_t* A; const bf16_t* Bt; int M, N, K; };
 
 struct StaticOrder {
-    int nM, nN, nwg, G, c;
-    __host__ __device__ void init(int M, int N, int G_, int c_) { nM = M / BM; nN = N / BM; nwg = nM * nN; G = G_; c = c_; }
+    int nM, nN, nwg, G, c, ntk, split;
+    __host__ __device__ void init(int M, int N, int G_, int c_, int K_ = 0, int split_ = 0) { nM = M / BM; nN = N / BM; nwg = nM * nN; G = G_; c = c_; ntk = K_ / BK; split = split_; }
+    __host__ __device__ void map(int wgid, Unit& u) const {
+        { const int q = nwg / NXCD, r = nwg % NXCD, xcd = wgid % NXCD, off = wgid / NXCD; wgid = (xcd < r ? xcd * (q + 1) : r * (q + 1) + (xcd - r) * q) + off; }
+        const int nig = WGM * nN, gid = wgid / nig, fm = gid * WGM, gsz = (nM - fm) < WGM ? (nM - fm) : WGM;
+        u.pm = fm + ((wgid % nig) % gsz); u.pn = (wgid % nig) / gsz;
+    }
     __host__ __device__ bool next(int i, Unit& u) const {
-        const long L = (long)i * G + c; if (L >= nwg) return false;
-        int wgid = (int)L; { const int q = nwg / NXCD, r = nwg % NXCD, xcd = wgid % NXCD, off = wgid / NXCD; wgid = (xcd < r ? xcd * (q + 1) : r * (q + 1) + (xcd - r) * q) + off; }
-        const int nig = WGM * nN, gid = wgid / nig, fm = gid * WGM, gsz = (nM - fm) < WGM ? (nM - fm) : WGM;
-        u.pm = fm + ((wgid % nig) % gsz); u.pn = (wgid % nig) / gsz; return true;
+        const long L = (long)i * G + c;
+        const int nfull = split ? (nwg / G) * G : nwg;
+        if (L < nfull) { map((int)L, u); u.kt0 = 0; u.nt = ntk; u.part = 0; return true; }
+        if (!split || i != nwg / G) return false;
+        const int rem = nwg - nfull, ways = G / rem, j = c / ways, kp = c % ways;
+        if (j >= rem) return false;
+        const int P = ntk / 2, p0 = kp * P / ways, p1 = (kp + 1) * P / ways;
+        if (p1 <= p0) return false;
+        map(nfull + j, u); u.kt0 = 2 * p0; u.nt = 2 * (p1 - p0); u.part = 1; return true;
     }
     __device__ __forceinline__ void a_ready(const Unit&) const {}
     __device__ __forceinline__ void done(const Unit&) const {}
@@ -70,16 +103,24 @@
 };
 
 __device__ __forceinline__ float silu_f(float g) { return g * __builtin_amdgcn_rcpf(1.0f + __builtin_amdgcn_exp2f(-1.4426950408889634f * g)); }
+constexpr float NEPS = 1e-6f;
 struct EpiSwiglu {
     static constexpr bool PERM = true, AFTER_DRAIN = false;
-    bf16_t* O; int ldc;
+    int l, half;
     __device__ __forceinline__ void operator()(const f32x4 (&acc)[2][2][4][2], const Unit& u, int wr, int wc, int fr, int fq) const {
+        const auto kp = KARGS(); unsigned char* ws = kp->ws;
+        bf16_t* O = (bf16_t*)(ws + WS_TMP + T_ACT); constexpr int ldc = DFF; const float* SS = (const float*)(ws + WS_SS) + (size_t)(l * 3 + (half ? 2 : 0)) * MT;
+        const float* SW = (const float*)(ws + WS_SWUP) + (size_t)(l * 2 + half) * 9 * 5632;
         const int row0 = u.pm * BM + wr * 64 + fr; const int col0 = u.pn * HALF + wc * 32 + 8 * fq;
+        const int mb = u.pm < 128 ? (u.pm >> 4) : 8;
+        const float* swp = SW + (size_t)mb * 5632 + col0;
+        const f32x4 sg0 = *(const f32x4*)swp, sg1 = *(const f32x4*)(swp + 4), su0 = *(const f32x4*)(swp + 2816), su1 = *(const f32x4*)(swp + 2820);
 #pragma unroll
         for (int ai = 0; ai < 2; ++ai)
 #pragma unroll
-            for (int m = 0; m < 4; ++m) { bf16_t* rowp = O + (size_t)(row0 + ai * HALF + m * 16) * ldc + col0;
-                const f32x4 g0 = acc[ai][0][m][0], g1 = acc[ai][0][m][1], u0 = acc[ai][1][m][0], u1 = acc[ai][1][m][1];
+            for (int m = 0; m < 4; ++m) { const int row = row0 + ai * HALF + m * 16; bf16_t* rowp = O + (size_t)row * ldc + col0;
+                const float rstd = __builtin_amdgcn_rsqf(SS[row] * (1.0f / 1024.0f) + NEPS);
+                const f32x4 g0 = acc[ai][0][m][0] * rstd + sg0, g1 = acc[ai][0][m][1] * rstd + sg1, u0 = acc[ai][1][m][0] * rstd + su0, u1 = acc[ai][1][m][1] * rstd + su1;
                 f32x4 v0, v1;
 #pragma unroll
                 for (int i = 0; i < 4; ++i) { v0[i] = silu_f(g0[i]) * u0[i]; v1[i] = silu_f(g1[i]) * u1[i]; }
@@ -87,35 +128,74 @@
                 *(u32x4*)rowp = w; }
     }
 };
+struct EpiBf16N {
+    static constexpr bool PERM = true, AFTER_DRAIN = false;
+    bf16_t* O; int ldc; int ssidx, l;
+    __device__ __forceinline__ void operator()(const f32x4 (&acc)[2][2][4][2], const Unit& u, int wr, int wc, int fr, int fq) const {
+        const auto kp = KARGS(); unsigned char* ws = kp->ws;
+        const float* SS = ssidx >= 0 ? (const float*)(ws + WS_SS) + (size_t)ssidx * MT : nullptr; const float* SW = (const float*)(ws + WS_SWPR) + (size_t)l * 9 * 3072; constexpr int ldsw = 3072;
+        const int row0 = u.pm * BM + wr * 64 + fr; const int col0 = u.pn * BM + wc * 32 + 8 * fq;
+        const int mb = u.pm < 128 ? (u.pm >> 4) : 8;
+        f32x4 bv[2][2];
+#pragma unroll
+        for (int bj = 0; bj < 2; ++bj)
+#pragma unroll
+            for (int n = 0; n < 2; ++n) bv[bj][n] = SS ? *(const f32x4*)(SW + (size_t)mb * ldsw + col0 + bj * HALF + 4 * n) : (f32x4){0.f, 0.f, 0.f, 0.f};
+#pragma unroll
+        for (int ai = 0; ai < 2; ++ai)
+#pragma unroll
+            for (int m = 0; m < 4; ++m) { const int row = row0 + ai * HALF + m * 16; bf16_t* rowp = O + (size_t)row * ldc + col0;
+                const float rstd = SS ? __builtin_amdgcn_rsqf(SS[row] * (1.0f / 1024.0f) + NEPS) : 1.0f;
+#pragma unroll
+                for (int bj = 0; bj < 2; ++bj) { const f32x4 v0 = acc[ai][bj][m][0] * rstd + bv[bj][0], v1 = acc[ai][bj][m][1] * rstd + bv[bj][1];
+                    u32x4 w; w.x = cvt_pk_bf16(v0[0], v0[1]); w.y = cvt_pk_bf16(v0[2], v0[3]); w.z = cvt_pk_bf16(v1[0], v1[1]); w.w = cvt_pk_bf16(v1[2], v1[3]);
+                    *(u32x4*)(rowp + bj * HALF) = w; } }
+    }
+};
 struct EpiRes {
     static constexpr bool PERM = false, AFTER_DRAIN = false;
-    const float* srcL; const float* srcC; float* dstL; float* dstC; const float* gate; float f;
+    int l, s;
     __device__ __forceinline__ void operator()(const f32x4 (&acc)[2][2][4][2], const Unit& u, int wr, int wc, int fr, int fq) const {
+        const auto kp = KARGS(); unsigned char* ws = kp->ws;
+        const bool first = (l == 0 && s == 2);
+        float* dstL = kp->out; float* dstC = (float*)(ws + WS_XC);
+        const float* srcL = first ? kp->in[0] : dstL; const float* srcC = first ? kp->in[2] : dstC;
+        const float* gate = (const float*)(ws + WS_MOD) + (size_t)l * 9 * 9216 + (s == 2 ? 2 : (s == 9 ? 5 : 8)) * 1024; const float f = s == 9 ? 1.0f : 0.5f;
+        const int nxt = s == 2 ? l * 3 + 1 : (s == 9 ? l * 3 + 2 : l * 3 + 3);
+        const float* gm = nxt < 12 ? (const float*)(ws + WS_GM) + (size_t)nxt * 9 * 1024 : nullptr;
+        bf16_t* XG = s == 9 ? (bf16_t*)(ws + WS_TMP + T_XG2) : (bf16_t*)(ws + WS_XN); float* SS = (float*)(ws + WS_SS) + (size_t)(nxt < 12 ? nxt : 0) * MT;
         const int pm = u.pm; const int mb = pm < 128 ? (pm >> 4) : 8;
         const float* src = pm < 128 ? srcL + (size_t)pm * 256 * 1024 : srcC + (size_t)(pm - 128) * 256 * 1024;
         float* dst = pm < 128 ? dstL + (size_t)pm * 256 * 1024 : dstC + (size_t)(pm - 128) * 256 * 1024;
         const float* gp = gate + (size_t)mb * 9216;
         const int col0 = u.pn * BM + wc * 32 + 4 * fq;
-        f32x4 gv[2][2];
+        f32x4 gv[2][2], gmv[2][2];
 #pragma unroll
         for (int bj = 0; bj < 2; ++bj)
 #pragma unroll
-            for (int n = 0; n < 2; ++n) gv[bj][n] = *(const f32x4*)(gp + col0 + bj * HALF + n * 16) * f;
+            for (int n = 0; n < 2; ++n) { gv[bj][n] = *(const f32x4*)(gp + col0 + bj * HALF + n * 16) * f;
+                gmv[bj][n] = gm ? *(const f32x4*)(gm + (size_t)mb * 1024 + col0 + bj * HALF + n * 16) : (f32x4){0.f, 0.f, 0.f, 0.f}; }
 #pragma unroll
         for (int ai = 0; ai < 2; ++ai)
 #pragma unroll
-            for (int m = 0; m < 4; ++m) { const int r = ai * HALF + wr * 64 + m * 16 + fr; const size_t off = (size_t)r * 1024 + col0;
+            for (int m = 0; m < 4; ++m) { const int r = ai * HALF + wr * 64 + m * 16 + fr; const size_t off = (size_t)r * 1024 + col0; float ss = 0.f;
 #pragma unroll
                 for (int bj = 0; bj < 2; ++bj)
 #pragma unroll
                     for (int n = 0; n < 2; ++n) { const f32x4 b = *(const f32x4*)(src + off + bj * HALF + n * 16);
-                        *(f32x4*)(dst + off + bj * HALF + n * 16) = b + gv[bj][n] * acc[ai][bj][m][n]; } }
+                        const f32x4 o = b + gv[bj][n] * acc[ai][bj][m][n];
+                        *(f32x4*)(dst + off + bj * HALF + n * 16) = o;
+                        if (gm) { ss += (o[0] * o[0] + o[1] * o[1]) + (o[2] * o[2] + o[3] * o[3]); const f32x4 xg = o * gmv[bj][n];
+                            u32x2 w; w.x = cvt_pk_bf16(xg[0], xg[1]); w.y = cvt_pk_bf16(xg[2], xg[3]);
+                            *(u32x2*)(XG + (size_t)pm * 256 * 1024 + off + bj * HALF + n * 16) = w; } }
+                if (gm) { ss += __shfl_xor(ss, 16); ss += __shfl_xor(ss, 32);
+                    if (fq == 0) __hip_atomic_fetch_add(SS + pm * 256 + r, ss, __ATOMIC_RELAXED, __HIP_MEMORY_SCOPE_AGENT); } }
     }
 };
 template <class Epi, class Sched, bool ALIGN_EPI = false, bool SP2 = false>
 __device__ __forceinline__ void gemm_phase(PG8_LAS unsigned char* lds, const Gemm g, const Sched& S, const Epi& E) {
     int tid_ = threadIdx.x; asm volatile("" : "+v"(tid_)); const int tid = tid_, wid = __builtin_amdgcn_readfirstlane(tid >> 6), lane = tid & 63, wr = wid >> 2, wc = wid & 3, fr = lane & 15, fq = lane >> 4;
-    const int K = g.K, nt = K / BK;
+    const int K = g.K;
     unsigned voffA[2], voffB[2];
 #pragma unroll
     for (int i = 0; i < 2; ++i) { int R, C; stage_rc(tid * 16 + i * 8192, R, C); const int Rb = Epi::PERM ? ((R & ~31) + perm32(R & 31)) : R;
@@ -149,7 +229,7 @@
 #pragma unroll
                 for (int n = 0; n < 2; ++n) acc[a][b][m][n] = (f32x4){0.f, 0.f, 0.f, 0.f};
     bf16x8 At[4][2], B0[2][2], B1[2][2];
-    const char* cA = (const char*)g.A + (size_t)cur.pm * tstep; const char* cB = (const char*)g.Bt + (size_t)cur.pn * tstep;
+    const char* cA = (const char*)g.A + (size_t)cur.pm * tstep + (size_t)cur.kt0 * kstep; const char* cB = (const char*)g.Bt + (size_t)cur.pn * tstep + (size_t)cur.kt0 * kstep;
     S.a_ready(cur);
     if constexpr (SP2) {
         PG8_STAGE(PG8_SB(0, 0), cB, voffB); PG8_STAGE(PG8_SB(0, 1), cB + hstep, voffB); PG8_STAGE(PG8_SA(0, 0), cA, voffA); PG8_STAGE(PG8_SA(0, 1), cA + hstep, voffA);
@@ -166,7 +246,8 @@
     }
     for (;;) {
         const bool has_next = S.next(ui + 1, nxt);
-        const char* nA = has_next ? (const char*)g.A + (size_t)nxt.pm * tstep : cA; const char* nB = has_next ? (const char*)g.Bt + (size_t)nxt.pn * tstep : cB;
+        const char* nA = has_next ? (const char*)g.A + (size_t)nxt.pm * tstep + (size_t)nxt.kt0 * kstep : cA; const char* nB = has_next ? (const char*)g.Bt + (size_t)nxt.pn * tstep + (size_t)nxt.kt0 * kstep : cB;
+        const int nt = cur.nt;
         for (int t = 0; t < nt; t += 2) {
             const bool last = (t == nt - 2);
             const char* a1 = cA + (size_t)(t + 1) * kstep;
@@ -434,30 +515,23 @@
 #ifndef AEN
 #define AEN 7
 #endif
+#ifndef REP_ATTN
+#define REP_ATTN 1
+#endif
+#ifndef REP_UP
+#define REP_UP 1
+#endif
+#ifndef REP_NORM
+#define REP_NORM 1
+#endif
+#ifndef REP_PLAIN
+#define REP_PLAIN 1
+#endif
 
 #define LAS __attribute__((address_space(3)))
-typedef unsigned short bf16_t;
 typedef float f32x4 __attribute__((ext_vector_type(4)));
 typedef unsigned u32x4v __attribute__((ext_vector_type(4)));
 typedef unsigned u32x2v __attribute__((ext_vector_type(2)));
-
-constexpr int DM = 1024, NB = 8, SEQ = 4096, ML = NB * SEQ, CTXL = 256, MC = NB * CTXL, MT = ML + MC, DFF = 2816, DEPTH = 4;
-constexpr float EPS = 1e-6f;
-constexpr float LOG2_THETA = 13.287712379549449f;
-constexpr size_t MiB = 1u << 20;
-constexpr size_t WS_MOD = 1 * MiB, WS_XC = 4 * MiB, WS_W = 12 * MiB, WS_XN = 172 * MiB, WS_TMP = 240 * MiB, WS_END = 530 * MiB;
-constexpr size_t W_LAYER = 17301504, W_13A = 0, W_2A = 5767168, W_13B = 8650752, W_2B = 14417920;
-constexpr size_t W_MX = 69206016, W_ASZ = 2949120, W_A_IN = 0, W_A_UQ = 786432, W_A_UKV = 1376256, W_A_O = 1900544;
-constexpr size_t W_MXB = W_MX + 2 * W_ASZ, W_B_QKV = 0, W_B_O = 1572864;
-constexpr size_t W_MXC = W_MXB + 2621440, W_C_QKV = 0, W_C_O = 3145728;
-static_assert(W_MXC + 4194304 == 81920000 && WS_W + 81920000ull * 2 <= WS_XN, "weight map");
-constexpr size_t T_ACT = 0;
-constexpr size_t T_AQ = 0, T_ACQN = 102 * MiB, T_ACKVN = 128 * MiB, T_AKR = 146 * MiB, T_AKV = 152 * MiB, T_APROJ = 152 * MiB;
-constexpr size_t T_PROJ = 0;
-static_assert(WS_TMP + T_AKV + (size_t)MT * 2048 * 2 <= WS_END && WS_TMP + (size_t)MT * 3072 * 2 <= WS_END, "tmp map");
-constexpr int LDS_BYTES = 147456;
-
-struct KP { const float* in[25]; float* out; unsigned char* ws; };
 
 __device__ __forceinline__ unsigned f2bf(float f) { unsigned u = __builtin_bit_cast(unsigned, f); return (u + 0x7fffu + ((u >> 16) & 1u)) >> 16; }
 __device__ __forceinline__ unsigned pk2(float lo, float hi) { return f2bf(lo) | (f2bf(hi) << 16); }
@@ -502,6 +576,29 @@
     else if (job == 26)   { src = p.in[21]; K = 1024; N = 3072; dst = Wb + W_MXC + W_C_QKV; }
     else                  { src = p.in[23]; K = 1024; N = 1024; dst = Wb + W_MXC + W_C_O; }
 }
+__device__ __forceinline__ void gemv9_item(LAS float* sv, LAS float* red, const float* W, int ldw, int N, int n0, const float* bias, float* out, int ldo, int tid) {
+    const int cg4 = tid & 31, ks = tid >> 5;
+    const bool cv = n0 + cg4 * 4 < N;
+    const float* wp = W + (size_t)(ks * 64) * ldw + n0 + cg4 * 4;
+    f32x4 acc[9];
+#pragma unroll
+    for (int j = 0; j < 9; ++j) acc[j] = (f32x4){0.f, 0.f, 0.f, 0.f};
+    if (cv) {
+#pragma unroll 4
+        for (int k = 0; k < 64; ++k) { const f32x4 w = *(const f32x4*)(wp + (size_t)k * ldw);
+#pragma unroll
+            for (int j = 0; j < 9; ++j) acc[j] += w * sv[j * 1024 + ks * 64 + k]; }
+    }
+#pragma unroll
+    for (int j = 0; j < 9; ++j) *(LAS f32x4*)(red + (ks * 9 + j) * 128 + cg4 * 4) = acc[j];
+    __syncthreads();
+    for (int e = tid; e < 9 * 128; e += 512) { const int j = e >> 7, cidx = e & 127;
+        if (n0 + cidx < N) { float s = bias ? bias[n0 + cidx] : 0.f;
+#pragma unroll
+            for (int q = 0; q < 16; ++q) s += red[(q * 9 + j) * 128 + cidx];
+            out[(size_t)j * ldo + n0 + cidx] = s; } }
+    __syncthreads();
+}
 __device__ __forceinline__ void prologue_phase(const KP& p, LAS unsigned char* lds, int tid, int lane, int wave, int G) {
     bf16_t* Wb = (bf16_t*)(p.ws + WS_W);
     {
@@ -511,26 +608,12 @@
         for (int e = tid; e < 9 * 1024; e += 512) { const float x = e < 8192 ? c[e] : cc[e - 8192]; sv[e] = x / (1.0f + __expf(-x)); }
         __syncthreads();
         float* MOD = (float*)(p.ws + WS_MOD);
-        const int cg4 = tid & 31, ks = tid >> 5;
         for (int item = blockIdx.x; item < 288; item += G) {
             const int colg = item * 128, l = colg / 9216, n0 = colg % 9216;
-            const float* wp = p.in[5] + ((size_t)l * 1024 + ks * 64) * 9216 + n0 + cg4 * 4;
-            f32x4 acc[9];
-#pragma unroll
-            for (int j = 0; j < 9; ++j) acc[j] = (f32x4){0.f, 0.f, 0.f, 0.f};
-#pragma unroll 4
-            for (int k = 0; k < 64; ++k) { const f32x4 w = *(const f32x4*)(wp + (size_t)k * 9216);
-#pragma unroll
-                for (int j = 0; j < 9; ++j) acc[j] += w * sv[j * 1024 + ks * 64 + k]; }
-#pragma unroll
-            for (int j = 0; j < 9; ++j) *(LAS f32x4*)(red + (ks * 9 + j) * 128 + cg4 * 4) = acc[j];
-            __syncthreads();
-            for (int e = tid; e < 9 * 128; e += 512) { const int j = e >> 7, cidx = e & 127; float s = p.in[6][(size_t)l * 9216 + n0 + cidx];
-#pragma unroll
-                for (int q = 0; q < 16; ++q) s += red[(q * 9 + j) * 128 + cidx];
-                MOD[((size_t)l * 9 + j) * 9216 + n0 + cidx] = s; }
-            __syncthreads();
+            gemv9_item(sv, red, p.in[5] + (size_t)l * 1024 * 9216, 9216, 9216, n0, p.in[6] + (size_t)l * 9216, MOD + (size_t)l * 9 * 9216, 9216, tid);
         }
+        float* SS = (float*)(p.ws + WS_SS);
+        for (int e = blockIdx.x * 512 + tid; e < 12 * MT / 4; e += G * 512) *(f32x4*)(SS + (size_t)e * 4) = (f32x4){0.f, 0.f, 0.f, 0.f};
     }
     __syncthreads();
     {
@@ -548,6 +631,46 @@
         for (int e = blockIdx.x * 512 + tid; e < 2 * 64 * 1024 / 8; e += G * 512) { const int j = e / 8192, r = e % 8192;
             *(u32x4v*)(Wb + W_MX + (size_t)j * W_ASZ + W_A_IN + (size_t)704 * 1024 + (size_t)r * 8) = (u32x4v){0u, 0u, 0u, 0u}; }
     }
+}
+
+__device__ __forceinline__ void pre_phase(const KP& p, LAS unsigned char* lds, int tid, int lane, int wave, int G) {
+    const float* MOD = (const float*)(p.ws + WS_MOD);
+    {
+        LAS float* sv = (LAS float*)lds; LAS float* red = (LAS float*)(lds + 40960);
+        float* SWUP = (float*)(p.ws + WS_SWUP); float* SWPR = (float*)(p.ws + WS_SWPR);
+        for (int it = blockIdx.x; it < 400; it += G) {
+            const float* W; int ldw, N, n0, l, chunk; float* out; int ldo;
+            if (it < 352) { const int job = it / 44; l = job >> 1; const int half = job & 1; W = p.in[half ? 9 : 7] + (size_t)l * 1024 * 5632; ldw = 5632; N = 5632; n0 = (it % 44) * 128; chunk = half ? 6 : 0; out = SWUP + (size_t)job * 9 * 5632; ldo = 5632; }
+            else { int r = it - 352; chunk = 3; ldo = 3072;
+                if (r < 6) { l = 0; W = p.in[11]; N = 704; }
+                else if (r < 18) { r -= 6; l = 1; W = p.in[17]; N = 1536; }
+                else if (r < 42) { r -= 18; l = 2; W = p.in[21]; N = 3072; }
+                else { r -= 42; l = 3; W = p.in[11] + (size_t)1024 * 704; N = 704; }
+                ldw = N; n0 = r * 128; out = SWPR + (size_t)l * 9 * 3072; }
+            for (int e = tid; e < 9 * 1024; e += 512) sv[e] = MOD[((size_t)l * 9 + (e >> 10)) * 9216 + chunk * 1024 + (e & 1023)];
+            __syncthreads();
+            gemv9_item(sv, red, W, ldw, N, n0, nullptr, out, ldo, tid);
+        }
+    }
+    { float* GM = (float*)(p.ws + WS_GM);
+      for (int e = blockIdx.x * 512 + tid; e < 12 * 9 * 1024; e += G * 512) { const int col = e & 1023, mb = (e >> 10) % 9, lw = (e >> 10) / 9, l = lw / 3, w = lw % 3;
+          GM[e] = p.in[4][(size_t)lw * 1024 + col] * (1.0f + MOD[((size_t)l * 9 + mb) * 9216 + (3 * w + 1) * 1024 + col]); } }
+    { const int gw = blockIdx.x * 8 + wave, NGW = G * 8; bf16_t* XN = (bf16_t*)(p.ws + WS_XN); float* SS = (float*)(p.ws + WS_SS);
+      const float* g = p.in[4];
+      for (int row = gw; row < MT; row += NGW) {
+          const int mb = row < ML ? (row >> 12) : 8;
+          const float* xr = row < ML ? p.in[0] + (size_t)row * DM : p.in[2] + (size_t)(row - ML) * DM;
+          const float* sc = MOD + (size_t)mb * 9216 + 1024;
+          float ss = 0.f;
+#pragma unroll
+          for (int j = 0; j < 4; ++j) { const int col = (lane + 64 * j) * 4; const f32x4 v = *(const f32x4*)(xr + col);
+              ss += (v.x * v.x + v.y * v.y) + (v.z * v.z + v.w * v.w);
+              const f32x4 y = v * (*(const f32x4*)(g + col)) * (*(const f32x4*)(sc + col) + 1.0f);
+              u32x2v w; w.x = pk2(y.x, y.y); w.y = pk2(y.z, y.w);
+              *(u32x2v*)(XN + (size_t)row * DM + col) = w; }
+          ss = wave_sum(ss);
+          if (lane == 0) SS[row] = ss;
+      } }
 }
 
 __device__ __forceinline__ void norm_phase(const float* xL, const float* xC, const float* g, const float* shift, const float* scale, bf16_t* XN, int gw, int NGW, int lane) {
@@ -721,12 +844,14 @@
     unsigned char* ws = p.ws;
     bf16_t* Wb = (bf16_t*)(ws + WS_W); bf16_t* XN = (bf16_t*)(ws + WS_XN); float* XC = (float*)(ws + WS_XC); float* MOD = (float*)(ws + WS_MOD);
     unsigned char* tmp = ws + WS_TMP;
-    int phase = 0;
+    int phase = 0, repc = 0;
 #define SEAM() do { ++phase; if (phase > ph_lo && phase < ph_hi) grid.sync(); } while (0)
 #define ACTIVE() (phase >= ph_lo && phase < ph_hi)
 #if EN & 64
     if (ACTIVE()) { int tl_ = threadIdx.x; asm volatile("" : "+v"(tl_)); prologue_phase(p, lds, tl_, tl_ & 63, __builtin_amdgcn_readfirstlane(tl_ >> 6), G); }
 #endif
+    SEAM();
+    if (ACTIVE()) { int tl_ = threadIdx.x; asm volatile("" : "+v"(tl_)); pre_phase(p, lds, tl_, tl_ & 63, __builtin_amdgcn_readfirstlane(tl_ >> 6), G); }
     SEAM();
     for (int l = 0; l < DEPTH; ++l) {
         const int kind = l % 3, jm = l / 3;
@@ -735,53 +860,47 @@
         for (int s = 0; s < 13; ++s) {
             int type;
             switch (s) {
-            case 0: case 3: case 10: type = T_NORM; break;
             case 1: case 11: type = T_UP; break;
             case 2: case 9: case 12: type = T_RES; break;
             case 4: type = T_PLAIN; break;
             case 5: type = kind == 0 ? T_ELT_A1 : (kind == 1 ? T_ELT_B : T_SKIP); break;
             case 6: type = kind == 0 ? T_PLAIN : T_SKIP; break;
             case 7: type = kind == 0 ? T_ELT_A2 : T_SKIP; break;
-            default: type = T_ATTN; break;
+            case 8: type = T_ATTN; break;
+            default: type = T_SKIP; break;
             }
             if (type == T_SKIP) continue;
             if (ACTIVE()) {
                 int tl_ = threadIdx.x; asm volatile("" : "+v"(tl_)); const int lane = tl_ & 63; const int gw = blockIdx.x * 8 + __builtin_amdgcn_readfirstlane(tl_ >> 6);
-                const bool first = (l == 0 && s <= 2);
-                const float* xsL = first ? p.in[0] : p.out; const float* xsC = first ? p.in[2] : XC;
                 switch (type) {
-#if EN & 1
-                case T_NORM: { const int which = s == 0 ? 0 : (s == 3 ? 1 : 2);
-                    norm_phase(xsL, xsC, p.in[4] + (size_t)(l * 3 + which) * DM, modl + (3 * which) * DM, modl + (3 * which + 1) * DM, XN, gw, NGW, lane); } break;
-#endif
 #if EN & 2
-                case T_UP: { pg8::Gemm g{XN, WL + (s == 1 ? W_13A : W_13B), MT, 2 * DFF, DM}; pg8::StaticOrder S; S.init(MT, 2 * DFF, G, (int)blockIdx.x);
-                    pg8::EpiSwiglu E{(bf16_t*)(tmp + T_ACT), DFF};
+                case T_UP: { const int half = s == 1 ? 0 : 1;
+                    pg8::Gemm g{half ? (const bf16_t*)(tmp + T_XG2) : XN, WL + (half ? W_13B : W_13A), MT, 2 * DFF, DM}; pg8::StaticOrder S; S.init(MT, 2 * DFF, G, (int)blockIdx.x, DM, 0);
+                    pg8::EpiSwiglu E{l, half};
                     pg8::gemm_phase<pg8::EpiSwiglu, pg8::StaticOrder, true, true>(lds, g, S, E); } break;
 #endif
 #if EN & 4
-                case T_RES: { const bf16_t* gA; const bf16_t* gB; int gK; const float* gate; float gf;
-                    if (s == 9) { gA = XN; gK = 1024; gate = modl + 5 * DM; gf = 1.0f;
-                        gB = kind == 0 ? Wb + W_MX + (size_t)jm * W_ASZ + W_A_O : (kind == 1 ? Wb + W_MXB + W_B_O : Wb + W_MXC + W_C_O); }
-                    else { gA = (const bf16_t*)(tmp + T_ACT); gK = DFF; gf = 0.5f; gate = modl + (s == 2 ? 2 : 8) * DM; gB = WL + (s == 2 ? W_2A : W_2B); }
-                    pg8::Gemm g{gA, gB, MT, DM, gK}; pg8::StaticOrder S; S.init(MT, DM, G, (int)blockIdx.x);
-                    pg8::EpiRes E{xsL, xsC, p.out, XC, gate, gf};
+                case T_RES: { const bf16_t* gA; const bf16_t* gB; int gK;
+                    if (s == 9) { gA = XN; gK = 1024; gB = kind == 0 ? Wb + W_MX + (size_t)jm * W_ASZ + W_A_O : (kind == 1 ? Wb + W_MXB + W_B_O : Wb + W_MXC + W_C_O); }
+                    else { gA = (const bf16_t*)(tmp + T_ACT); gK = DFF; gB = WL + (s == 2 ? W_2A : W_2B); }
+                    pg8::Gemm g{gA, gB, MT, DM, gK}; pg8::StaticOrder S; S.init(MT, DM, G, (int)blockIdx.x, gK, 0);
+                    pg8::EpiRes E{l, s};
                     pg8::gemm_phase<pg8::EpiRes, pg8::StaticOrder, true, true>(lds, g, S, E); } break;
 #endif
 #if EN & 8
                 case T_PLAIN: {
                     const int ngem = s == 6 ? 2 : 1;
                     for (int gi = 0; gi < ngem; ++gi) {
-                        const bf16_t* gA; const bf16_t* gB; int gN, gK; bf16_t* gO;
-                        if (s == 4) { gA = XN; gK = 1024;
+                        const bf16_t* gA; const bf16_t* gB; int gN, gK; bf16_t* gO; int ssidx = -1;
+                        if (s == 4) { gA = XN; gK = 1024; ssidx = l * 3 + 1;
                             if (kind == 0)      { gB = Wb + W_MX + (size_t)jm * W_ASZ + W_A_IN; gN = 768; gO = (bf16_t*)(tmp + T_APROJ); }
                             else if (kind == 1) { gB = Wb + W_MXB + W_B_QKV; gN = 1536; gO = (bf16_t*)(tmp + T_PROJ); }
                             else                { gB = Wb + W_MXC + W_C_QKV; gN = 3072; gO = (bf16_t*)(tmp + T_PROJ); } }
                         else if (gi == 0) { gA = (const bf16_t*)(tmp + T_ACQN); gB = Wb + W_MX + (size_t)jm * W_ASZ + W_A_UQ; gN = 1536; gK = 384; gO = (bf16_t*)(tmp + T_AQ); }
                         else { gA = (const bf16_t*)(tmp + T_ACKVN); gB = Wb + W_MX + (size_t)jm * W_ASZ + W_A_UKV; gN = 2048; gK = 256; gO = (bf16_t*)(tmp + T_AKV); }
-                        pg8::Gemm g{gA, gB, MT, gN, gK}; pg8::StaticOrder S; S.init(MT, gN, G, (int)blockIdx.x);
-                        pg8::EpiBf16<0> E{gO, gN, nullptr, 0, 0, 1.f};
-                        pg8::gemm_phase<pg8::EpiBf16<0>, pg8::StaticOrder, true, true>(lds, g, S, E);
+                        pg8::Gemm g{gA, gB, MT, gN, gK}; pg8::StaticOrder S; S.init(MT, gN, G, (int)blockIdx.x, gK, 0);
+                        pg8::EpiBf16N E{gO, gN, ssidx, l};
+                        pg8::gemm_phase<pg8::EpiBf16N, pg8::StaticOrder, true, true>(lds, g, S, E);
                         __syncthreads();
                     } } break;
 #endif
@@ -798,6 +917,8 @@
                 }
             }
             SEAM();
+            { const int nrep_ = (type == T_ATTN) ? REP_ATTN : (type == T_UP) ? REP_UP : (type == T_PLAIN) ? REP_PLAIN : 1;
+              if (repc + 1 < nrep_) { ++repc; --s; } else repc = 0; }
         }
     }
     if (ACTIVE()) { int tl_ = threadIdx.x; asm volatile("" : "+v"(tl_)); final_norm_phase(p.out, p.in[24], blockIdx.x * 8 + __builtin_amdgcn_readfirstlane(tl_ >> 6), NGW, tl_ & 63); }
```

New measurement: 10.39 ms. About the same (-0.5%).
